# Optimization experiments

Hardware: AMD Instinct MI355X
Metric: run time of the kernel (lower is better)

The kernel has to match this reference:

```python
"""Hybrid diffusion / flow-matching backbone trunk over latent tokens with an un-noised context prefix.

DEPTH interleaved layers; layer i uses token mixer (i mod 4):
  0: multi-head latent attention (low-rank compressed KV, decoupled 2-D axial rotary key)
  1: bidirectional S5 diagonal complex state-space layer (64 groups x 16 channels, 64-dim states) + GLU
  2: 2-D neighbourhood attention (8 x 16 clamped window) with per-head relative position bias
  3: grouped-query attention with QK-norm and 2-D axial rotary positions, 128-query blocks
Each layer is followed by a dense SwiGLU FFN. Every sub-layer is pre-RMSNorm + adaLN
(shift, scale, gate from SiLU(c) for latent tokens, from SiLU(c_ctx) for context tokens).
Context tokens pass through the same weights, read only context tokens; latent tokens read
all context tokens plus their latent keys in one softmax (or start their scans from the
final context state of the same direction).

Inputs: x (BATCH, SEQ, D_MODEL), c (BATCH, D_MODEL), ctx (BATCH, CTX_LEN, D_MODEL),
c_ctx (D_MODEL,), per-layer weights. Output: latent stream (BATCH, SEQ, D_MODEL).
"""
import math
import jax
import jax.numpy as jnp
from jax import lax

D_MODEL = 1024
BATCH = 32
SEQ = 2048
DEPTH = 4

GRID_W = 64
CTX_LEN = 256
N_MIXERS = 4
EPS = 1e-6
ROPE_THETA = 10000.0
Q_BLOCK = 128
NEG_INF = -1e30

MLA_HEADS = 16
MLA_NOPE = 64
MLA_ROPE = 32
MLA_QK = MLA_NOPE + MLA_ROPE
MLA_V = 64
MLA_Q_LORA = 384
MLA_KV_LORA = 256

S5_GROUP = 16
S5_GROUPS = D_MODEL // S5_GROUP
S5_STATE = 64
S5_DT_MIN = 1e-3
S5_DT_MAX = 1e-1

NA_HEADS = 16
NA_HEAD_DIM = D_MODEL // NA_HEADS
NA_WIN_H = 8
NA_WIN_W = 16

GQA_HEADS = 8
GQA_KV_HEADS = 2
GQA_HEAD_DIM = D_MODEL // GQA_HEADS

FFN_HIDDEN = -(-(8 * D_MODEL) // (3 * 256)) * 256


def rmsnorm(x, g):
    xf = x.astype(jnp.float32)
    y = xf * lax.rsqrt(jnp.mean(xf * xf, axis=-1, keepdims=True) + EPS)
    return (y * g.astype(jnp.float32)).astype(x.dtype)


def modulate(x, g, shift, scale):
    return rmsnorm(x, g) * (1 + scale) + shift


def ada_terms(cvec, w, b):
    m = jax.nn.silu(cvec) @ w + b
    return jnp.split(m[..., None, :], 6, axis=-1)


def swiglu(h, w_in, w_out):
    a, b = jnp.split(h @ w_in, 2, axis=-1)
    return (jax.nn.silu(a) * b) @ w_out


def axial_rope_tables(n_tokens, rot_dim):
    t = jnp.arange(n_tokens, dtype=jnp.int32)
    axis_dim = rot_dim // 2
    inv_freq = ROPE_THETA ** (-jnp.arange(0, axis_dim, 2, dtype=jnp.float32) / axis_dim)

    def table(pos):
        ang = pos.astype(jnp.float32)[:, None] * inv_freq[None, :]
        return jnp.cos(ang), jnp.sin(ang)

    return table(t // GRID_W), table(t % GRID_W)


def rotate_pairs(x, cos, sin):
    d2 = x.shape[-1] // 2
    x1, x2 = x[..., :d2], x[..., d2:]
    c, s = cos[:, None, :], sin[:, None, :]
    return jnp.concatenate([x1 * c - x2 * s, x1 * s + x2 * c], axis=-1).astype(x.dtype)


def apply_axial_rope(x, tables):
    (cos_r, sin_r), (cos_c, sin_c) = tables
    half = x.shape[-1] // 2
    return jnp.concatenate([rotate_pairs(x[..., :half], cos_r, sin_r),
                            rotate_pairs(x[..., half:], cos_c, sin_c)], axis=-1)


def ctx_attention(q, k, v):
    B, C, H, dk = q.shape
    Hk = k.shape[2]
    qg = q.reshape(B, C, Hk, H // Hk, dk)
    s = jnp.einsum('bqkgd,bnkd->bkgqn', qg, k).astype(jnp.float32) * (dk ** -0.5)
    p = jax.nn.softmax(s, axis=-1).astype(v.dtype)
    o = jnp.einsum('bkgqn,bnkd->bqkgd', p, v)
    return o.reshape(B, C, H, v.shape[-1])


def latent_attention(q, kc, vc, kl, vl):
    B, S, H, dk = q.shape
    Hk = kl.shape[2]
    G = H // Hk
    dv = vl.shape[-1]
    k = jnp.concatenate([kc, kl], axis=1)
    v = jnp.concatenate([vc, vl], axis=1)
    nb = S // Q_BLOCK
    qb = q.reshape(B, nb, Q_BLOCK, Hk, G, dk).transpose(1, 0, 2, 3, 4, 5)
    scale = dk ** -0.5

    def one_block(qi):
        s = jnp.einsum('bqkgd,bnkd->bkgqn', qi, k).astype(jnp.float32) * scale
        p = jax.nn.softmax(s, axis=-1).astype(v.dtype)
        return jnp.einsum('bkgqn,bnkd->bqkgd', p, v)

    o = lax.map(one_block, qb)
    return o.transpose(1, 0, 2, 3, 4, 5).reshape(B, S, H, dv)


def qk_normed_qkv(h, w_qkv, n_q, n_kv, dh, g_qn, g_kn, tables, need_q):
    B, L, _ = h.shape
    q_cols = n_q * dh
    if need_q:
        z = h @ w_qkv
        q = rmsnorm(z[..., :q_cols].reshape(B, L, n_q, dh), g_qn)
        kv = z[..., q_cols:]
    else:
        q = None
        kv = h @ w_qkv[:, q_cols:]
    k = rmsnorm(kv[..., :n_kv * dh].reshape(B, L, n_kv, dh), g_kn)
    v = kv[..., n_kv * dh:].reshape(B, L, n_kv, dh)
    if tables is not None:
        k = apply_axial_rope(k, tables)
        if need_q:
            q = apply_axial_rope(q, tables)
    return q, k, v


def mla_queries(h, w_in, g_q, w_uq, g_qn, tables):
    B, L, _ = h.shape
    cq = rmsnorm(h @ w_in[:, :MLA_Q_LORA], g_q)
    q = rmsnorm((cq @ w_uq).reshape(B, L, MLA_HEADS, MLA_QK), g_qn)
    if tables is not None:
        q = jnp.concatenate([q[..., :MLA_NOPE], apply_axial_rope(q[..., MLA_NOPE:], tables)], axis=-1)
    return q


def mla_keys_values(h, w_in, g_kv, w_ukv, g_kn, tables):
    B, L, _ = h.shape
    z = h @ w_in[:, MLA_Q_LORA:]
    ckv = rmsnorm(z[..., :MLA_KV_LORA], g_kv)
    k_rope = jnp.broadcast_to(z[..., None, MLA_KV_LORA:], (B, L, MLA_HEADS, MLA_ROPE))
    kv = (ckv @ w_ukv).reshape(B, L, MLA_HEADS, MLA_NOPE + MLA_V)
    k = rmsnorm(jnp.concatenate([kv[..., :MLA_NOPE], k_rope], axis=-1), g_kn)
    if tables is not None:
        k = jnp.concatenate([k[..., :MLA_NOPE], apply_axial_rope(k[..., MLA_NOPE:], tables)], axis=-1)
    return k, kv[..., MLA_NOPE:]


def mla_mixer(hc, hl, w_in, g_q, g_kv, w_uq, w_ukv, g_qn, g_kn, w_o, tables, ctx_out):
    B, S, _ = hl.shape
    kc, vc = mla_keys_values(hc, w_in, g_kv, w_ukv, g_kn, None)
    kl, vl = mla_keys_values(hl, w_in, g_kv, w_ukv, g_kn, tables)
    ql = mla_queries(hl, w_in, g_q, w_uq, g_qn, tables)
    yl = latent_attention(ql, kc, vc, kl, vl).reshape(B, S, MLA_HEADS * MLA_V) @ w_o
    yc = None
    if ctx_out:
        qc = mla_queries(hc, w_in, g_q, w_uq, g_qn, None)
        yc = ctx_attention(qc, kc, vc).reshape(B, hc.shape[1], MLA_HEADS * MLA_V) @ w_o
    return yc, yl


def s5_discretise(a_re, a_im, log_dt, b_re, b_im):
    f32 = jnp.float32
    a_re, a_im = a_re.astype(f32), a_im.astype(f32)
    b_re, b_im = b_re.astype(f32), b_im.astype(f32)
    dt = jnp.exp(log_dt.astype(f32))[:, None]
    mag = jnp.exp(dt * a_re)
    ab_re = mag * jnp.cos(dt * a_im)
    ab_im = mag * jnp.sin(dt * a_im)
    den = a_re * a_re + a_im * a_im
    nr = ab_re - 1.0
    f_re = (nr * a_re + ab_im * a_im) / den
    f_im = (ab_im * a_re - nr * a_im) / den
    bb_re = f_re[..., None] * b_re - f_im[..., None] * b_im
    bb_im = f_re[..., None] * b_im + f_im[..., None] * b_re
    return ab_re, ab_im, bb_re, bb_im


def complex_affine_combine(e1, e2):
    a1r, a1i, b1r, b1i = e1
    a2r, a2i, b2r, b2i = e2
    return (a2r * a1r - a2i * a1i, a2r * a1i + a2i * a1r,
            a2r * b1r - a2i * b1i + b2r, a2r * b1i + a2i * b1r + b2i)


def s5_scan(ab_re, ab_im, bu_re, bu_im, reverse):
    L = bu_re.shape[1]
    a_re = jnp.broadcast_to(ab_re, (1, L) + ab_re.shape)
    a_im = jnp.broadcast_to(ab_im, (1, L) + ab_im.shape)
    _, _, h_re, h_im = lax.associative_scan(complex_affine_combine, (a_re, a_im, bu_re, bu_im),
                                            reverse=reverse, axis=1)
    return h_re, h_im


def s5_drive(u, bb_re, bb_im):
    return (jnp.einsum('blgc,gpc->blgp', u, bb_re), jnp.einsum('blgc,gpc->blgp', u, bb_im))


def s5_readout(h_re, h_im, c_re, c_im):
    return jnp.einsum('blgp,gcp->blgc', h_re, c_re) - jnp.einsum('blgp,gcp->blgc', h_im, c_im)


def s5_glu(y, w_glu):
    g = jax.nn.gelu(y)
    a, b = jnp.split(g @ w_glu, 2, axis=-1)
    return a * jax.nn.sigmoid(b)


def s5_mixer(hc, hl, a_re, a_im, log_dt, b_re, b_im, c_re, c_im, d_skip, w_glu, ctx_out):
    f32 = jnp.float32
    B, S, D = hl.shape
    C = hc.shape[1]
    uc = hc.astype(f32).reshape(B, C, S5_GROUPS, S5_GROUP)
    ul = hl.astype(f32).reshape(B, S, S5_GROUPS, S5_GROUP)
    yl = d_skip.astype(f32) * hl.astype(f32)
    yc = d_skip.astype(f32) * hc.astype(f32) if ctx_out else None
    for direction in range(2):
        reverse = direction == 1
        ab_re, ab_im, bb_re, bb_im = s5_discretise(a_re[direction], a_im[direction], log_dt[direction],
                                                   b_re[direction], b_im[direction])
        cr, ci = c_re[direction].astype(f32), c_im[direction].astype(f32)
        bc_re, bc_im = s5_drive(uc, bb_re, bb_im)
        sc_re, sc_im = s5_scan(ab_re, ab_im, bc_re, bc_im, reverse)
        edge_c = 0 if reverse else C - 1
        h0_re, h0_im = sc_re[:, edge_c], sc_im[:, edge_c]
        bl_re, bl_im = s5_drive(ul, bb_re, bb_im)
        edge_l = S - 1 if reverse else 0
        bl_re = bl_re.at[:, edge_l].add(ab_re * h0_re - ab_im * h0_im)
        bl_im = bl_im.at[:, edge_l].add(ab_re * h0_im + ab_im * h0_re)
        sl_re, sl_im = s5_scan(ab_re, ab_im, bl_re, bl_im, reverse)
        yl = yl + s5_readout(sl_re, sl_im, cr, ci).reshape(B, S, D)
        if ctx_out:
            yc = yc + s5_readout(sc_re, sc_im, cr, ci).reshape(B, C, D)
    out_l = s5_glu(yl.astype(hl.dtype), w_glu)
    out_c = s5_glu(yc.astype(hc.dtype), w_glu) if ctx_out else None
    return out_c, out_l


def na_mixer(hc, hl, w_qkv, g_qn, g_kn, rpb, w_o, ctx_out):
    B, S, _ = hl.shape
    rows = S // GRID_W
    kh = min(NA_WIN_H, rows)
    qc, kc, vc = qk_normed_qkv(hc, w_qkv, NA_HEADS, NA_HEADS, NA_HEAD_DIM, g_qn, g_kn, None, ctx_out)
    ql, kl, vl = qk_normed_qkv(hl, w_qkv, NA_HEADS, NA_HEADS, NA_HEAD_DIM, g_qn, g_kn, None, True)
    grid = (B, rows, GRID_W, NA_HEADS, NA_HEAD_DIM)
    q_grid, k_grid, v_grid = ql.reshape(grid), kl.reshape(grid), vl.reshape(grid)
    j = jnp.arange(GRID_W)
    col_start = jnp.clip(j - NA_WIN_W // 2, 0, GRID_W - NA_WIN_W)
    col_ok = (j[None, :] >= col_start[:, None]) & (j[None, :] < col_start[:, None] + NA_WIN_W)
    col_idx = jnp.clip(j[None, :] - j[:, None] + NA_WIN_W - 1, 0, 2 * NA_WIN_W - 2)
    key_ok = jnp.broadcast_to(col_ok[:, None, :], (GRID_W, kh, GRID_W)).reshape(GRID_W, kh * GRID_W)
    scale = NA_HEAD_DIM ** -0.5
    n_ctx = kc.shape[1]

    def one_row(i):
        r0 = jnp.clip(i - kh // 2, 0, rows - kh)
        kb = lax.dynamic_slice_in_dim(k_grid, r0, kh, axis=1).reshape(B, kh * GRID_W, NA_HEADS, NA_HEAD_DIM)
        vb = lax.dynamic_slice_in_dim(v_grid, r0, kh, axis=1).reshape(B, kh * GRID_W, NA_HEADS, NA_HEAD_DIM)
        qi = lax.dynamic_index_in_dim(q_grid, i, axis=1, keepdims=False)
        row_idx = r0 + jnp.arange(kh) - i + NA_WIN_H - 1
        bias = rpb[:, row_idx][:, :, col_idx]
        bias = bias.transpose(0, 2, 1, 3).reshape(NA_HEADS, GRID_W, kh * GRID_W).astype(jnp.float32)
        s_lat = jnp.einsum('bqhd,bkhd->bhqk', qi, kb).astype(jnp.float32) * scale + bias
        s_lat = jnp.where(key_ok, s_lat, NEG_INF)
        s_ctx = jnp.einsum('bqhd,bkhd->bhqk', qi, kc).astype(jnp.float32) * scale
        p = jax.nn.softmax(jnp.concatenate([s_ctx, s_lat], axis=-1), axis=-1).astype(vb.dtype)
        return (jnp.einsum('bhqk,bkhd->bqhd', p[..., :n_ctx], vc)
                + jnp.einsum('bhqk,bkhd->bqhd', p[..., n_ctx:], vb))

    o = lax.map(one_row, jnp.arange(rows))
    yl = o.transpose(1, 0, 2, 3, 4).reshape(B, S, NA_HEADS * NA_HEAD_DIM) @ w_o
    yc = None
    if ctx_out:
        yc = ctx_attention(qc, kc, vc).reshape(B, n_ctx, NA_HEADS * NA_HEAD_DIM) @ w_o
    return yc, yl


def gqa_mixer(hc, hl, w_qkv, g_qn, g_kn, w_o, tables, ctx_out):
    B, S, _ = hl.shape
    qc, kc, vc = qk_normed_qkv(hc, w_qkv, GQA_HEADS, GQA_KV_HEADS, GQA_HEAD_DIM, g_qn, g_kn, None, ctx_out)
    ql, kl, vl = qk_normed_qkv(hl, w_qkv, GQA_HEADS, GQA_KV_HEADS, GQA_HEAD_DIM, g_qn, g_kn, tables, True)
    yl = latent_attention(ql, kc, vc, kl, vl).reshape(B, S, GQA_HEADS * GQA_HEAD_DIM) @ w_o
    yc = None
    if ctx_out:
        yc = ctx_attention(qc, kc, vc).reshape(B, hc.shape[1], GQA_HEADS * GQA_HEAD_DIM) @ w_o
    return yc, yl


def setup_inputs(seed: int = 0) -> dict:
    key = jax.random.key(seed)
    keys = jax.random.split(key, 64)
    counter = iter(range(64))
    f32 = jnp.float32
    D = D_MODEL
    G, P, CG = S5_GROUPS, S5_STATE, S5_GROUP
    nA, nB, nC, nD = (len(range(k, DEPTH, N_MIXERS)) for k in range(N_MIXERS))

    def nrm(shape, scale):
        return scale * jax.random.normal(keys[next(counter)], shape, f32)

    def gain(shape):
        return 1.0 + nrm(shape, 0.05)

    n_idx = jnp.arange(S5_STATE, dtype=f32)
    return {
        'x': nrm((BATCH, SEQ, D), 1.0),
        'c': nrm((BATCH, D), 1.0),
        'ctx': nrm((BATCH, CTX_LEN, D), 1.0),
        'c_ctx': nrm((D,), 1.0),
        'ada_w': nrm((DEPTH, D, 6 * D), 0.5 * D ** -0.5),
        'ada_b': nrm((DEPTH, 6 * D), 0.02),
        'norm_mix': gain((DEPTH, D)),
        'norm_ffn': gain((DEPTH, D)),
        'ffn_w_in': nrm((DEPTH, D, 2 * FFN_HIDDEN), D ** -0.5),
        'ffn_w_out': nrm((DEPTH, FFN_HIDDEN, D), FFN_HIDDEN ** -0.5),
        'mla_w_in': nrm((nA, D, MLA_Q_LORA + MLA_KV_LORA + MLA_ROPE), D ** -0.5),
        'mla_g_q': gain((nA, MLA_Q_LORA)),
        'mla_g_kv': gain((nA, MLA_KV_LORA)),
        'mla_w_uq': nrm((nA, MLA_Q_LORA, MLA_HEADS * MLA_QK), MLA_Q_LORA ** -0.5),
        'mla_w_ukv': nrm((nA, MLA_KV_LORA, MLA_HEADS * (MLA_NOPE + MLA_V)), MLA_KV_LORA ** -0.5),
        'mla_g_qn': gain((nA, MLA_QK)),
        'mla_g_kn': gain((nA, MLA_QK)),
        'mla_w_o': nrm((nA, MLA_HEADS * MLA_V, D), (MLA_HEADS * MLA_V) ** -0.5),
        's5_a_re': -0.5 + nrm((nB, 2, G, P), 0.01),
        's5_a_im': jnp.pi * n_idx + nrm((nB, 2, G, P), 0.01),
        's5_log_dt': jax.random.uniform(keys[next(counter)], (nB, 2, G), f32,
                                        math.log(S5_DT_MIN), math.log(S5_DT_MAX)),
        's5_b_re': nrm((nB, 2, G, P, CG), (2 * CG) ** -0.5),
        's5_b_im': nrm((nB, 2, G, P, CG), (2 * CG) ** -0.5),
        's5_c_re': nrm((nB, 2, G, CG, P), P ** -0.5),
        's5_c_im': nrm((nB, 2, G, CG, P), P ** -0.5),
        's5_d': nrm((nB, D), 0.5),
        's5_w_glu': nrm((nB, D, 2 * D), D ** -0.5),
        'na_w_qkv': nrm((nC, D, 3 * NA_HEADS * NA_HEAD_DIM), D ** -0.5),
        'na_g_qn': gain((nC, NA_HEAD_DIM)),
        'na_g_kn': gain((nC, NA_HEAD_DIM)),
        'na_rpb': nrm((nC, NA_HEADS, 2 * NA_WIN_H - 1, 2 * NA_WIN_W - 1), 0.1),
        'na_w_o': nrm((nC, NA_HEADS * NA_HEAD_DIM, D), (NA_HEADS * NA_HEAD_DIM) ** -0.5),
        'gqa_w_qkv': nrm((nD, D, (GQA_HEADS + 2 * GQA_KV_HEADS) * GQA_HEAD_DIM), D ** -0.5),
        'gqa_g_qn': gain((nD, GQA_HEAD_DIM)),
        'gqa_g_kn': gain((nD, GQA_HEAD_DIM)),
        'gqa_w_o': nrm((nD, GQA_HEADS * GQA_HEAD_DIM, D), (GQA_HEADS * GQA_HEAD_DIM) ** -0.5),
    }


def reference(x, c, ctx, c_ctx, ada_w, ada_b, norm_mix, norm_ffn, ffn_w_in, ffn_w_out,
              mla_w_in, mla_g_q, mla_g_kv, mla_w_uq, mla_w_ukv, mla_g_qn, mla_g_kn, mla_w_o,
              s5_a_re, s5_a_im, s5_log_dt, s5_b_re, s5_b_im, s5_c_re, s5_c_im, s5_d, s5_w_glu,
              na_w_qkv, na_g_qn, na_g_kn, na_rpb, na_w_o,
              gqa_w_qkv, gqa_g_qn, gqa_g_kn, gqa_w_o):
    S = x.shape[1]
    mla_tables = axial_rope_tables(S, MLA_ROPE)
    gqa_tables = axial_rope_tables(S, GQA_HEAD_DIM)
    xl, xc = x, ctx
    for i in range(DEPTH):
        kind, j = i % N_MIXERS, i // N_MIXERS
        ctx_out = i < DEPTH - 1
        sh_l, sc_l, gt_l, sh2_l, sc2_l, gt2_l = ada_terms(c, ada_w[i], ada_b[i])
        sh_c, sc_c, gt_c, sh2_c, sc2_c, gt2_c = ada_terms(c_ctx, ada_w[i], ada_b[i])
        hl = modulate(xl, norm_mix[i], sh_l, sc_l)
        hc = modulate(xc, norm_mix[i], sh_c, sc_c)
        if kind == 0:
            yc, yl = mla_mixer(hc, hl, mla_w_in[j], mla_g_q[j], mla_g_kv[j], mla_w_uq[j], mla_w_ukv[j],
                               mla_g_qn[j], mla_g_kn[j], mla_w_o[j], mla_tables, ctx_out)
        elif kind == 1:
            yc, yl = s5_mixer(hc, hl, s5_a_re[j], s5_a_im[j], s5_log_dt[j], s5_b_re[j], s5_b_im[j],
                              s5_c_re[j], s5_c_im[j], s5_d[j], s5_w_glu[j], ctx_out)
        elif kind == 2:
            yc, yl = na_mixer(hc, hl, na_w_qkv[j], na_g_qn[j], na_g_kn[j], na_rpb[j], na_w_o[j], ctx_out)
        else:
            yc, yl = gqa_mixer(hc, hl, gqa_w_qkv[j], gqa_g_qn[j], gqa_g_kn[j], gqa_w_o[j], gqa_tables, ctx_out)
        xl = xl + gt_l * yl
        xl = xl + gt2_l * swiglu(modulate(xl, norm_ffn[i], sh2_l, sc2_l), ffn_w_in[i], ffn_w_out[i])
        if ctx_out:
            xc = xc + gt_c * yc
            xc = xc + gt2_c * swiglu(modulate(xc, norm_ffn[i], sh2_c, sc2_c), ffn_w_in[i], ffn_w_out[i])
    return xl
```

## Files before the change

### kernel.hip

```cpp
#include <hip/hip_runtime.h>
#include <hip/hip_cooperative_groups.h>
#include <cstdio>
#include <cstring>
namespace cg = cooperative_groups;

#define DI __device__ __forceinline__
#define LAS __attribute__((address_space(3)))
typedef unsigned short bf16_t;
typedef short bf16x8 __attribute__((ext_vector_type(8)));
typedef short s16x4 __attribute__((ext_vector_type(4)));
typedef float f32x4 __attribute__((ext_vector_type(4)));
typedef float f32x16 __attribute__((ext_vector_type(16)));
typedef unsigned u32x4 __attribute__((ext_vector_type(4)));
typedef unsigned u32x2 __attribute__((ext_vector_type(2)));
typedef __bf16 bf2_t __attribute__((ext_vector_type(2)));
typedef float f2_t __attribute__((ext_vector_type(2)));

constexpr int NB = 32, SEQ = 2048, CTXL = 256, TT = 2304, NR = NB * TT, DM = 1024, FH = 2816;
constexpr float EPS = 1e-6f, LOG2E = 1.4426950408889634f, L2_10000 = 13.287712379549449f;
constexpr int LDS_BYTES = 131072;

enum { I_X, I_C, I_CTX, I_CCTX, I_ADAW, I_ADAB, I_NMIX, I_NFFN, I_FWIN, I_FWOUT,
       I_MWIN, I_MGQ, I_MGKV, I_MWUQ, I_MWUKV, I_MGQN, I_MGKN, I_MWO,
       I_SARE, I_SAIM, I_SLDT, I_SBRE, I_SBIM, I_SCRE, I_SCIM, I_SD, I_SWGLU,
       I_NWQKV, I_NGQN, I_NGKN, I_NRPB, I_NWO, I_GWQKV, I_GGQN, I_GGKN, I_GWO, N_IN };

constexpr size_t SZ_WFI = (size_t)5632 * 1024 * 2, SZ_WFO = (size_t)1024 * 2816 * 2;
constexpr size_t OFF_WFI = 0;
constexpr size_t OFF_WFO = OFF_WFI + 4 * SZ_WFI;
constexpr size_t OFF_WMI = OFF_WFO + 4 * SZ_WFO;
constexpr size_t OFF_WUQ = OFF_WMI + (size_t)768 * 1024 * 2;
constexpr size_t OFF_WUKV = OFF_WUQ + (size_t)1536 * 384 * 2;
constexpr size_t OFF_WMO = OFF_WUKV + (size_t)2048 * 256 * 2;
constexpr size_t OFF_WGLU = OFF_WMO + (size_t)1024 * 1024 * 2;
constexpr size_t OFF_WNQ = OFF_WGLU + (size_t)2048 * 1024 * 2;
constexpr size_t OFF_WNO = OFF_WNQ + (size_t)3072 * 1024 * 2;
constexpr size_t OFF_WGQ = OFF_WNO + (size_t)1024 * 1024 * 2;
constexpr size_t OFF_WGO = OFF_WGQ + (size_t)1536 * 1024 * 2;
constexpr size_t OFF_ADA = OFF_WGO + (size_t)1024 * 1024 * 2;
constexpr size_t OFF_XC = OFF_ADA + (size_t)4 * 33 * 6144 * 4;
constexpr size_t OFF_HB = OFF_XC + (size_t)NB * CTXL * 1024 * 4;
constexpr size_t OFF_BIG = OFF_HB + (size_t)NR * 1024 * 2;
constexpr size_t OFF_KV = OFF_BIG;
constexpr size_t OFF_QB = OFF_KV + (size_t)NR * 2560 * 2;
constexpr size_t OFF_CQN = OFF_QB + (size_t)NR * 1536 * 2;
constexpr size_t OFF_CKVN = OFF_CQN + (size_t)NR * 384 * 2;
constexpr size_t OFF_KR = OFF_CKVN + (size_t)NR * 256 * 2;
constexpr size_t WS_NEED = OFF_KR + (size_t)NR * 32 * 2;

struct Params {
    const float* in[N_IN];
    float* out;
    unsigned char* ws;
    int ph_lo, ph_hi;
};

DI unsigned pk_bf16(float a, float b) { f2_t v = {a, b}; bf2_t r = __builtin_convertvector(v, bf2_t); return __builtin_bit_cast(unsigned, r); }
DI float bf_lo(unsigned u) { return __uint_as_float(u << 16); }
DI float bf_hi(unsigned u) { return __uint_as_float(u & 0xffff0000u); }
DI float wsum(float v) {
#pragma unroll
    for (int o = 32; o > 0; o >>= 1) v += __shfl_xor(v, o);
    return v;
}
DI int otid() { int t = threadIdx.x; asm volatile("" : "+v"(t)); return t; }
DI int obid() { int b = blockIdx.x; asm volatile("" : "+s"(b)); return b; }
DI int clampi(int v, int lo, int hi) { return v < lo ? lo : (v > hi ? hi : v); }
DI float fexp2(float x) { return __builtin_amdgcn_exp2f(x); }
DI float frcp(float x) { return __builtin_amdgcn_rcpf(x); }
DI float silu_f(float a) { return a * frcp(1.f + __expf(-a)); }
DI float sigmoid_f(float a) { return frcp(1.f + __expf(-a)); }
DI float gelu_tanh(float y) {
    const float z = 0.7978845608028654f * (y + 0.044715f * y * y * y);
    const float t = 1.f - 2.f * frcp(__expf(2.f * z) + 1.f);
    return 0.5f * y * (1.f + t);
}
DI void unpack8(const u32x4 u, float* f) {
#pragma unroll
    for (int i = 0; i < 4; ++i) { f[2 * i] = bf_lo(u[i]); f[2 * i + 1] = bf_hi(u[i]); }
}
DI u32x4 pack8(const float* f) { return (u32x4){pk_bf16(f[0], f[1]), pk_bf16(f[2], f[3]), pk_bf16(f[4], f[5]), pk_bf16(f[6], f[7])}; }

namespace pg8 {
constexpr int BM = 256, BK = 64, HALF = 128, HTB = HALF * BK * 2, NXCD = 8, WGM = 8;
DI int lds_byte(int r, int c) { const int st = (r >> 4) * 2 + (c >> 5), rr = r & 15, cc = c & 31, ob = rr * 64 + cc * 2; return st * 1024 + (ob ^ (((ob >> 9) & 1) << 5)); }
DI void stage_rc(int b, int& R, int& C) { const int st = b / 1024, sb = b % 1024, swz = sb ^ (((sb >> 9) & 1) << 5); R = (st >> 1) * 16 + swz / 64; C = (st & 1) * 32 + (swz % 64) / 2; }
DI int perm32(int rho) { const int n = rho >> 4, i = rho & 15; return 8 * (i >> 2) + 4 * n + (i & 3); }
struct Unit { int pm, pn; };
struct Gemm { const bf16_t* A; const bf16_t* Bt; int M, N, K; };
struct Order {
    int nM, nN, nwg, G, c, skip;
    DI void init(int N, int G_, int c_, int skipctx) { skip = skipctx; nM = skipctx ? 256 : 288; nN = N / BM; nwg = nM * nN; G = G_; c = c_; }
    DI bool next(int i, Unit& u) const {
        const long L = (long)i * G + c; if (L >= nwg) return false;
        int wgid = (int)L; { const int q = nwg / NXCD, r = nwg % NXCD, xcd = wgid % NXCD, off = wgid / NXCD; wgid = (xcd < r ? xcd * (q + 1) : r * (q + 1) + (xcd - r) * q) + off; }
        const int nig = WGM * nN, gid = wgid / nig, fm = gid * WGM, gsz = (nM - fm) < WGM ? (nM - fm) : WGM;
        int pm = fm + ((wgid % nig) % gsz); u.pn = (wgid % nig) / gsz;
        if (skip) pm = pm + (pm >> 3) + 1;
        u.pm = pm; return true;
    }
};

DI float* tile_res_base(float* lat, float* xc, int pm) { const int bb = pm / 9, sub = pm - bb * 9; return sub == 0 ? xc + ((size_t)bb * CTXL << 10) : lat + ((size_t)(bb * SEQ + (sub - 1) * 256) << 10); }
DI int tile_ada_row(int pm) { const int bb = pm / 9, sub = pm - bb * 9; return sub == 0 ? 32 : bb; }

struct EpiStore {
    static constexpr bool PERM = true;
    bf16_t* O; int ldc; int remap;
    DI void operator()(const f32x4 (&acc)[2][2][4][2], const Unit& u, int wr, int wc, int fr, int fq) const {
        const int row0 = u.pm * BM + wr * 64 + fr, col0 = u.pn * BM + wc * 32 + 8 * fq;
#pragma unroll
        for (int ai = 0; ai < 2; ++ai)
#pragma unroll
            for (int m = 0; m < 4; ++m) {
                bf16_t* rowp = O + (size_t)(row0 + ai * HALF + m * 16) * ldc;
#pragma unroll
                for (int bj = 0; bj < 2; ++bj) {
                    const int c = col0 + bj * HALF; const int cc = remap ? (c >> 7) * 160 + (c & 127) : c;
                    const f32x4 v0 = acc[ai][bj][m][0], v1 = acc[ai][bj][m][1];
                    *(u32x4*)(rowp + cc) = (u32x4){pk_bf16(v0[0], v0[1]), pk_bf16(v0[2], v0[3]), pk_bf16(v1[0], v1[1]), pk_bf16(v1[2], v1[3])};
                }
            }
    }
};
struct EpiSwiglu {
    static constexpr bool PERM = true;
    bf16_t* O; int ldc;
    DI void operator()(const f32x4 (&acc)[2][2][4][2], const Unit& u, int wr, int wc, int fr, int fq) const {
        const int row0 = u.pm * BM + wr * 64 + fr, col0 = u.pn * HALF + wc * 32 + 8 * fq;
#pragma unroll
        for (int ai = 0; ai < 2; ++ai)
#pragma unroll
            for (int m = 0; m < 4; ++m) {
                float v[8];
#pragma unroll
                for (int n = 0; n < 2; ++n)
#pragma unroll
                    for (int i = 0; i < 4; ++i) v[n * 4 + i] = silu_f(acc[ai][0][m][n][i]) * acc[ai][1][m][n][i];
                *(u32x4*)(O + (size_t)(row0 + ai * HALF + m * 16) * ldc + col0) = pack8(v);
            }
    }
};
struct EpiGluRes {
    static constexpr bool PERM = true;
    float* lat; float* xc; const float* ada; int gidx;
    DI void operator()(const f32x4 (&acc)[2][2][4][2], const Unit& u, int wr, int wc, int fr, int fq) const {
        float* base = tile_res_base(lat, xc, u.pm);
        const float* gate = ada + (size_t)tile_ada_row(u.pm) * 6144 + gidx * 1024;
        const int col0 = u.pn * HALF + wc * 32 + 8 * fq;
        const f32x4 g0 = *(const f32x4*)(gate + col0), g1 = *(const f32x4*)(gate + col0 + 4);
#pragma unroll
        for (int ai = 0; ai < 2; ++ai)
#pragma unroll
            for (int m = 0; m < 4; ++m) {
                float* rp = base + ((size_t)(ai * HALF + wr * 64 + m * 16 + fr) << 10) + col0;
                f32x4 x0 = *(f32x4*)rp, x1 = *(f32x4*)(rp + 4);
#pragma unroll
                for (int i = 0; i < 4; ++i) {
                    x0[i] += g0[i] * (acc[ai][0][m][0][i] * sigmoid_f(acc[ai][1][m][0][i]));
                    x1[i] += g1[i] * (acc[ai][0][m][1][i] * sigmoid_f(acc[ai][1][m][1][i]));
                }
                *(f32x4*)rp = x0; *(f32x4*)(rp + 4) = x1;
            }
    }
};
struct EpiRes {
    static constexpr bool PERM = false;
    float* lat; float* xc; const float* ada; int gidx;
    DI void operator()(const f32x4 (&acc)[2][2][4][2], const Unit& u, int wr, int wc, int fr, int fq) const {
        float* base = tile_res_base(lat, xc, u.pm);
        const float* gate = ada + (size_t)tile_ada_row(u.pm) * 6144 + gidx * 1024;
        const int col0 = u.pn * BM + wc * 32 + 4 * fq;
        f32x4 gv[2][2];
#pragma unroll
        for (int bj = 0; bj < 2; ++bj)
#pragma unroll
            for (int n = 0; n < 2; ++n) gv[bj][n] = *(const f32x4*)(gate + col0 + bj * HALF + n * 16);
#pragma unroll
        for (int ai = 0; ai < 2; ++ai)
#pragma unroll
            for (int m = 0; m < 4; ++m) {
                float* rp = base + ((size_t)(ai * HALF + wr * 64 + m * 16 + fr) << 10) + col0;
#pragma unroll
                for (int bj = 0; bj < 2; ++bj)
#pragma unroll
                    for (int n = 0; n < 2; ++n) {
                        f32x4 x = *(f32x4*)(rp + bj * HALF + n * 16);
                        x += gv[bj][n] * acc[ai][bj][m][n];
                        *(f32x4*)(rp + bj * HALF + n * 16) = x;
                    }
            }
    }
};

template <class Epi>
DI void gemm_phase(LAS unsigned char* lds, const Gemm g, const Order& S, const Epi& E) {
    const int TIDX = otid(); const int BIDX = obid(); (void)TIDX; (void)BIDX;
    const int tid = TIDX, wid = __builtin_amdgcn_readfirstlane(tid >> 6), lane = tid & 63, wr = wid >> 2, wc = wid & 3, fr = lane & 15, fq = lane >> 4;
    const int K = g.K, nt = K / BK;
    unsigned voffA[2], voffB[2];
#pragma unroll
    for (int i = 0; i < 2; ++i) { int R, C; stage_rc(tid * 16 + i * 8192, R, C); const int Rb = Epi::PERM ? ((R & ~31) + perm32(R & 31)) : R;
        voffA[i] = (unsigned)(R * K + C) * 2u; voffB[i] = (unsigned)(Rb * K + C) * 2u; }
    const size_t kstep = (size_t)(BK * 2);
    const size_t hstep = (size_t)HALF * K * 2;
    const size_t tstep = 2 * hstep;
    const unsigned ldsw = (unsigned)wid * 1024u;
    const int aoff = lds_byte(wr * 64 + fr, fq * 8), boff = lds_byte(wc * 32 + fr, fq * 8);
#define PG8_SA(b, h) (((b) * 2 + (h)) * HTB)
#define PG8_SB(b, h) ((4 + (b) * 2 + (h)) * HTB)
#define PG8_STAGE(bufoff, gbase, voff) do { _Pragma("unroll") for (int _i = 0; _i < 2; ++_i) \
        __builtin_amdgcn_global_load_lds((const unsigned*)((const char*)(gbase) + (voff)[_i]), (LAS unsigned*)(lds + (bufoff) + ldsw + _i * 8192), 16, 0, 0); } while (0)
#define PG8_LDA(dst, b, h) do { _Pragma("unroll") for (int m = 0; m < 4; ++m) _Pragma("unroll") for (int k = 0; k < 2; ++k) dst[m][k] = *(const LAS bf16x8*)(lds + PG8_SA(b, h) + aoff + m * 2048 + k * 1024); } while (0)
#define PG8_LDB(dst, b, h) do { _Pragma("unroll") for (int n = 0; n < 2; ++n) _Pragma("unroll") for (int k = 0; k < 2; ++k) dst[n][k] = *(const LAS bf16x8*)(lds + PG8_SB(b, h) + boff + n * 2048 + k * 1024); } while (0)
#define PG8_MMA(ai, bj, At, Bt) do { __builtin_amdgcn_s_setprio(1); _Pragma("unroll") for (int m = 0; m < 4; ++m) _Pragma("unroll") for (int n = 0; n < 2; ++n) _Pragma("unroll") for (int k = 0; k < 2; ++k) \
        acc[ai][bj][m][n] = __builtin_amdgcn_mfma_f32_16x16x32_bf16(Bt[n][k], At[m][k], acc[ai][bj][m][n], 0, 0, 0); __builtin_amdgcn_s_setprio(0); } while (0)
#define PG8_WAIT_V(n) asm volatile("s_waitcnt vmcnt(" #n ")" ::: "memory")
#define PG8_WAIT_L(n) asm volatile("s_waitcnt lgkmcnt(" #n ")" ::: "memory")
#define PG8_BAR __builtin_amdgcn_s_barrier()
#define PG8_SCHED __builtin_amdgcn_sched_barrier(0)
    Unit cur, nxt; int ui = 0;
    if (!S.next(0, cur)) return;
    f32x4 acc[2][2][4][2];
#pragma unroll
    for (int a = 0; a < 2; ++a)
#pragma unroll
        for (int b = 0; b < 2; ++b)
#pragma unroll
            for (int m = 0; m < 4; ++m)
#pragma unroll
                for (int n = 0; n < 2; ++n) acc[a][b][m][n] = (f32x4){0.f, 0.f, 0.f, 0.f};
    bf16x8 At[4][2], B0[2][2], B1[2][2];
    const char* cA = (const char*)g.A + (size_t)cur.pm * tstep; const char* cB = (const char*)g.Bt + (size_t)cur.pn * tstep;
    PG8_STAGE(PG8_SB(0, 0), cB, voffB); PG8_STAGE(PG8_SA(0, 0), cA, voffA); PG8_STAGE(PG8_SB(0, 1), cB + hstep, voffB); PG8_STAGE(PG8_SA(0, 1), cA + hstep, voffA);
    if (wr == 1) PG8_BAR;
    PG8_WAIT_V(4); PG8_BAR;
    PG8_STAGE(PG8_SB(1, 0), cB + kstep, voffB); PG8_STAGE(PG8_SA(1, 0), cA + kstep, voffA); PG8_STAGE(PG8_SB(1, 1), cB + hstep + kstep, voffB);
    PG8_WAIT_V(6); PG8_BAR;
    for (;;) {
        const bool has_next = S.next(ui + 1, nxt);
        const char* nA = has_next ? (const char*)g.A + (size_t)nxt.pm * tstep : cA; const char* nB = has_next ? (const char*)g.Bt + (size_t)nxt.pn * tstep : cB;
        for (int t = 0; t < nt; t += 2) {
            const bool last = (t == nt - 2);
            const char* a1 = cA + (size_t)(t + 1) * kstep;
            const char* a2 = last ? nA : cA + (size_t)(t + 2) * kstep; const char* b2 = last ? nB : cB + (size_t)(t + 2) * kstep;
            const char* a3 = a2 + kstep; const char* b3 = b2 + kstep;
            PG8_LDB(B0, 0, 0); PG8_SCHED; PG8_LDA(At, 0, 0); PG8_STAGE(PG8_SA(1, 1), a1 + hstep, voffA);
            PG8_WAIT_L(8); PG8_BAR; PG8_WAIT_L(0); PG8_MMA(0, 0, At, B0); PG8_BAR; PG8_SCHED;
            PG8_LDB(B1, 0, 1); PG8_STAGE(PG8_SB(0, 0), b2, voffB);
            PG8_BAR; PG8_WAIT_L(0); PG8_MMA(0, 1, At, B1); PG8_BAR;
            PG8_LDA(At, 0, 1); PG8_STAGE(PG8_SA(0, 0), a2, voffA);
            PG8_BAR; PG8_WAIT_L(0); PG8_MMA(1, 0, At, B0); PG8_BAR; PG8_SCHED;
            PG8_STAGE(PG8_SB(0, 1), b2 + hstep, voffB);
            PG8_WAIT_V(6); PG8_BAR; PG8_MMA(1, 1, At, B1); PG8_BAR;
            PG8_LDB(B0, 1, 0); PG8_SCHED; PG8_LDA(At, 1, 0); PG8_STAGE(PG8_SA(0, 1), a2 + hstep, voffA);
            PG8_WAIT_L(8); PG8_BAR; PG8_WAIT_L(0); PG8_MMA(0, 0, At, B0); PG8_BAR; PG8_SCHED;
            PG8_LDB(B1, 1, 1); PG8_STAGE(PG8_SB(1, 0), b3, voffB);
            PG8_BAR; PG8_WAIT_L(0); PG8_MMA(0, 1, At, B1); PG8_BAR;
            PG8_LDA(At, 1, 1); PG8_STAGE(PG8_SA(1, 0), a3, voffA);
            PG8_BAR; PG8_WAIT_L(0); PG8_MMA(1, 0, At, B0); PG8_BAR; PG8_SCHED;
            PG8_STAGE(PG8_SB(1, 1), b3 + hstep, voffB);
            PG8_WAIT_V(6); PG8_BAR; PG8_MMA(1, 1, At, B1); PG8_BAR;
        }
        E(acc, cur, wr, wc, fr, fq);
        if (!has_next) break;
#pragma unroll
        for (int a = 0; a < 2; ++a)
#pragma unroll
            for (int b = 0; b < 2; ++b)
#pragma unroll
                for (int m = 0; m < 4; ++m)
#pragma unroll
                    for (int n = 0; n < 2; ++n) acc[a][b][m][n] = (f32x4){0.f, 0.f, 0.f, 0.f};
        cur = nxt; cA = nA; cB = nB; ++ui;
    }
    PG8_WAIT_V(0);
    if (wr == 0) PG8_BAR;
    PG8_BAR;
#undef PG8_SA
#undef PG8_SB
#undef PG8_STAGE
#undef PG8_LDA
#undef PG8_LDB
#undef PG8_MMA
#undef PG8_WAIT_V
#undef PG8_WAIT_L
#undef PG8_BAR
#undef PG8_SCHED
}
}

template <class Epi>
DI void run_gemm(LAS unsigned char* lds, const bf16_t* A, const bf16_t* Bt, int N, int K, int skipctx, const Epi& E) {
    const int BIDX = obid();
    pg8::Order S; S.init(N, (int)gridDim.x, BIDX, skipctx);
    pg8::Gemm g{A, Bt, NR, N, K};
    pg8::gemm_phase<Epi>(lds, g, S, E);
}

struct WDesc { const float* src; bf16_t* dst; int K, N, Nout, half; };
DI void prep_weight(LAS float* tile, const WDesc w) {
    const int TIDX = otid(); const int BIDX = obid(); (void)TIDX; (void)BIDX;
    const int tid = TIDX;
    const int ntk = w.K / 64, ntn = w.Nout / 64;
    for (int tidx = BIDX; tidx < ntk * ntn; tidx += gridDim.x) {
        const int kt = tidx % ntk, nt = tidx / ntk;
        const int n0 = nt * 64;
        int scol = n0;
        if (w.half) { const int t256 = n0 >> 8, ww = n0 & 255; scol = (ww >= 128 ? w.half : 0) + t256 * 128 + (ww & 127); }
        const int c4 = (tid & 15) * 4;
#pragma unroll
        for (int rr = 0; rr < 2; ++rr) {
            const int r = (tid >> 4) + rr * 32;
            f32x4 v = (f32x4){0.f, 0.f, 0.f, 0.f};
            if (scol + c4 < w.N) v = *(const f32x4*)(w.src + (size_t)(kt * 64 + r) * w.N + scol + c4);
#pragma unroll
            for (int i = 0; i < 4; ++i) tile[r * 65 + c4 + i] = v[i];
        }
        __syncthreads();
        {
            const int n = tid >> 3, kc = (tid & 7) * 8;
            float f[8];
#pragma unroll
            for (int i = 0; i < 8; ++i) f[i] = tile[(kc + i) * 65 + n];
            *(u32x4*)(w.dst + (size_t)(n0 + n) * w.K + kt * 64 + kc) = pack8(f);
        }
        __syncthreads();
    }
}

DI void ada_phase(const Params& p, float* ADA) {
    const int TIDX = otid(); const int BIDX = obid(); (void)TIDX; (void)BIDX;
    const int wave = __builtin_amdgcn_readfirstlane(TIDX >> 6), lane = TIDX & 63;
    const int gw = BIDX * 8 + wave, nw = gridDim.x * 8;
    const int v = lane < 33 ? lane : 32;
    const float* cv = v < 32 ? p.in[I_C] + v * 1024 : p.in[I_CCTX];
    for (int item = gw; item < 4 * 384; item += nw) {
        const int layer = item / 384, n0 = (item - layer * 384) * 16;
        const float* W = p.in[I_ADAW] + (size_t)layer * 1024 * 6144 + n0;
        float acc[16];
#pragma unroll
        for (int n = 0; n < 16; ++n) acc[n] = 0.f;
        for (int k0 = 0; k0 < 1024; k0 += 8) {
            float s[8];
            const f32x4 c0 = *(const f32x4*)(cv + k0), c1 = *(const f32x4*)(cv + k0 + 4);
#pragma unroll
            for (int i = 0; i < 4; ++i) { s[i] = silu_f(c0[i]); s[4 + i] = silu_f(c1[i]); }
#pragma unroll
            for (int kk = 0; kk < 8; ++kk) {
                const float* wr_ = W + (size_t)(k0 + kk) * 6144;
#pragma unroll
                for (int n = 0; n < 16; ++n) acc[n] += s[kk] * wr_[n];
            }
        }
        if (lane < 33) {
            float* o = ADA + ((size_t)layer * 33 + lane) * 6144 + n0;
            const float* bb = p.in[I_ADAB] + layer * 6144 + n0;
#pragma unroll
            for (int n = 0; n < 16; ++n) o[n] = acc[n] + bb[n];
        }
    }
}

DI void norm_phase(const float* lat_in, const float* ctx_in, float* lat_out, float* ctx_out, bool copy, const float* g,
                   const float* ada, int shidx, bf16_t* H, bool skipctx) {
    const int TIDX = otid(); const int BIDX = obid(); (void)TIDX; (void)BIDX;
    const int wave = TIDX >> 6, lane = TIDX & 63;
    for (int row = BIDX * 8 + wave; row < NR; row += gridDim.x * 8) {
        const int b = row / TT, t = row - b * TT;
        if (skipctx && t < CTXL) continue;
        const size_t ro = t < CTXL ? ((size_t)(b * CTXL + t) << 10) : ((size_t)(b * SEQ + t - CTXL) << 10);
        const float* src = (t < CTXL ? ctx_in : lat_in) + ro;
        const float* sh = ada + (size_t)(t < CTXL ? 32 : b) * 6144 + shidx * 1024;
        const float* sc = sh + 1024;
        f32x4 a[4];
        a[0] = *(const f32x4*)(src + lane * 8); a[1] = *(const f32x4*)(src + lane * 8 + 4);
        a[2] = *(const f32x4*)(src + 512 + lane * 8); a[3] = *(const f32x4*)(src + 512 + lane * 8 + 4);
        float ss = 0.f;
#pragma unroll
        for (int i = 0; i < 4; ++i)
#pragma unroll
            for (int j = 0; j < 4; ++j) ss += a[i][j] * a[i][j];
        ss = wsum(ss);
        const float r = rsqrtf(ss * (1.f / 1024.f) + EPS);
        if (copy) {
            float* dst = (t < CTXL ? ctx_out : lat_out) + ro;
            *(f32x4*)(dst + lane * 8) = a[0]; *(f32x4*)(dst + lane * 8 + 4) = a[1];
            *(f32x4*)(dst + 512 + lane * 8) = a[2]; *(f32x4*)(dst + 512 + lane * 8 + 4) = a[3];
        }
#pragma unroll
        for (int hf = 0; hf < 2; ++hf) {
            const int c0 = hf * 512 + lane * 8;
            float y[8];
#pragma unroll
            for (int q = 0; q < 2; ++q) {
                const f32x4 gv = *(const f32x4*)(g + c0 + q * 4), sv = *(const f32x4*)(sc + c0 + q * 4), hv = *(const f32x4*)(sh + c0 + q * 4);
#pragma unroll
                for (int j = 0; j < 4; ++j) y[q * 4 + j] = a[hf * 2 + q][j] * r * gv[j] * (1.f + sv[j]) + hv[j];
            }
            *(u32x4*)(H + ((size_t)row << 10) + c0) = pack8(y);
        }
    }
}

DI void mla_r1(const bf16_t* Z, bf16_t* CQN, bf16_t* CKVN, bf16_t* KR, const float* gq, const float* gkv) {
    const int TIDX = otid(); const int BIDX = obid(); (void)TIDX; (void)BIDX;
    const int wave = TIDX >> 6, lane = TIDX & 63;
    for (int row = BIDX * 8 + wave; row < NR; row += gridDim.x * 8) {
        const bf16_t* z = Z + (size_t)row * 768;
        float q[6], kv[4];
#pragma unroll
        for (int i = 0; i < 3; ++i) { const unsigned u = *(const unsigned*)(z + lane * 6 + 2 * i); q[2 * i] = bf_lo(u); q[2 * i + 1] = bf_hi(u); }
        { const u32x2 u = *(const u32x2*)(z + 384 + lane * 4); kv[0] = bf_lo(u[0]); kv[1] = bf_hi(u[0]); kv[2] = bf_lo(u[1]); kv[3] = bf_hi(u[1]); }
        unsigned kr = 0;
        if (lane < 16) kr = *(const unsigned*)(z + 640 + lane * 2);
        float sq = 0.f, sk = 0.f;
#pragma unroll
        for (int i = 0; i < 6; ++i) sq += q[i] * q[i];
#pragma unroll
        for (int i = 0; i < 4; ++i) sk += kv[i] * kv[i];
        sq = wsum(sq); sk = wsum(sk);
        const float rq = rsqrtf(sq * (1.f / 384.f) + EPS), rk = rsqrtf(sk * (1.f / 256.f) + EPS);
#pragma unroll
        for (int i = 0; i < 3; ++i) {
            const int c = lane * 6 + 2 * i;
            *(unsigned*)(CQN + (size_t)row * 384 + c) = pk_bf16(q[2 * i] * rq * gq[c], q[2 * i + 1] * rq * gq[c + 1]);
        }
        { const int c = lane * 4;
          *(u32x2*)(CKVN + (size_t)row * 256 + c) = (u32x2){pk_bf16(kv[0] * rk * gkv[c], kv[1] * rk * gkv[c + 1]), pk_bf16(kv[2] * rk * gkv[c + 2], kv[3] * rk * gkv[c + 3])}; }
        if (lane < 16) *(unsigned*)(KR + (size_t)row * 32 + lane * 2) = kr;
    }
}

DI void mla_rope8(float* v, int sub, int s) {
    const float pos = (float)((sub < 2) ? (s >> 6) : (s & 63));
    const bool isx2 = sub & 1;
#pragma unroll
    for (int i = 0; i < 8; ++i) {
        const float other = __shfl_xor(v[i], 1);
        const float ang = pos * fexp2(-(float)i * (L2_10000 / 8.f));
        const float c = __cosf(ang), sn = __sinf(ang);
        v[i] = isx2 ? (other * sn + v[i] * c) : (v[i] * c - other * sn);
    }
}

DI void mla_r2(bf16_t* QB, bf16_t* KV, const bf16_t* KR, const float* gqn, const float* gkn) {
    const int TIDX = otid(); const int BIDX = obid(); (void)TIDX; (void)BIDX;
    const int wave = TIDX >> 6, lane = TIDX & 63, hd = lane >> 2, sub = lane & 3;
    for (int row = BIDX * 8 + wave; row < NR; row += gridDim.x * 8) {
        const int b = row / TT, t = row - b * TT; const bool latent = t >= CTXL; const int s = t - CTXL;
        bf16_t* qp = QB + (size_t)row * 1536 + hd * 96;
        bf16_t* kp = KV + (size_t)row * 2560 + hd * 160;
        const u32x4 q0 = *(const u32x4*)(qp + sub * 16), q1 = *(const u32x4*)(qp + sub * 16 + 8), q2 = *(const u32x4*)(qp + 64 + sub * 8);
        const u32x4 k0 = *(const u32x4*)(kp + sub * 16), k1 = *(const u32x4*)(kp + sub * 16 + 8);
        const u32x4 v0 = *(const u32x4*)(kp + 64 + sub * 16), v1 = *(const u32x4*)(kp + 64 + sub * 16 + 8);
        const u32x4 k2 = *(const u32x4*)(KR + (size_t)row * 32 + sub * 8);
        asm volatile("s_waitcnt vmcnt(0)" ::: "memory");
        float qn[16], qr[8], kn[16], kr[8];
        unpack8(q0, qn); unpack8(q1, qn + 8); unpack8(q2, qr);
        unpack8(k0, kn); unpack8(k1, kn + 8); unpack8(k2, kr);
        float sq = 0.f, sk = 0.f;
#pragma unroll
        for (int i = 0; i < 16; ++i) { sq += qn[i] * qn[i]; sk += kn[i] * kn[i]; }
#pragma unroll
        for (int i = 0; i < 8; ++i) { sq += qr[i] * qr[i]; sk += kr[i] * kr[i]; }
        sq += __shfl_xor(sq, 1); sq += __shfl_xor(sq, 2);
        sk += __shfl_xor(sk, 1); sk += __shfl_xor(sk, 2);
        const float rq = rsqrtf(sq * (1.f / 96.f) + EPS), rk = rsqrtf(sk * (1.f / 96.f) + EPS);
#pragma unroll
        for (int i = 0; i < 16; ++i) { qn[i] *= rq * gqn[sub * 16 + i]; kn[i] *= rk * gkn[sub * 16 + i]; }
#pragma unroll
        for (int i = 0; i < 8; ++i) { qr[i] *= rq * gqn[64 + sub * 8 + i]; kr[i] *= rk * gkn[64 + sub * 8 + i]; }
        if (latent) { mla_rope8(qr, sub, s); mla_rope8(kr, sub, s); }
        *(u32x4*)(qp + sub * 16) = pack8(qn); *(u32x4*)(qp + sub * 16 + 8) = pack8(qn + 8); *(u32x4*)(qp + 64 + sub * 8) = pack8(qr);
        *(u32x4*)(kp + sub * 16) = pack8(kn); *(u32x4*)(kp + sub * 16 + 8) = pack8(kn + 8); *(u32x4*)(kp + 64 + sub * 8) = pack8(kr);
        *(u32x4*)(kp + 96 + sub * 16) = v0; *(u32x4*)(kp + 96 + sub * 16 + 8) = v1;
    }
}

template <int HD, int LPH, int ROPE>
DI void headnorm_phase(bf16_t* X, int stride, int nq, int koff, int nk, const float* gq, const float* gk) {
    const int TIDX = otid(); const int BIDX = obid(); (void)TIDX; (void)BIDX;
    constexpr int HPP = 64 / LPH;
    const int wave = TIDX >> 6, lane = TIDX & 63, sub = lane % LPH, hl = lane / LPH;
    for (int row = BIDX * 8 + wave; row < NR; row += gridDim.x * 8) {
        const int b = row / TT, t = row - b * TT; const bool latent = t >= CTXL; const int s = t - CTXL;
        for (int pass = 0; pass < 2; ++pass) {
            const int nh = pass ? nk : nq, base = pass ? koff : 0; const float* g = pass ? gk : gq;
            for (int h0 = 0; h0 < nh; h0 += HPP) {
                const int hd = h0 + hl; const bool act = hd < nh;
                bf16_t* ptr = X + (size_t)row * stride + base + hd * HD + sub * 16;
                u32x4 u0 = (u32x4){0, 0, 0, 0}, u1 = (u32x4){0, 0, 0, 0};
                if (act) { u0 = *(const u32x4*)ptr; u1 = *(const u32x4*)(ptr + 8); }
                float v[16]; unpack8(u0, v); unpack8(u1, v + 8);
                float ss = 0.f;
#pragma unroll
                for (int i = 0; i < 16; ++i) ss += v[i] * v[i];
#pragma unroll
                for (int o = 1; o < LPH; o <<= 1) ss += __shfl_xor(ss, o);
                const float rr = rsqrtf(ss * (1.f / HD) + EPS);
#pragma unroll
                for (int i = 0; i < 16; ++i) v[i] *= rr * g[sub * 16 + i];
                if (ROPE) {
                    if (latent) {
                        const int axis = sub >> 2; const bool isx2 = (sub >> 1) & 1;
                        const float pos = (float)(axis ? (s & 63) : (s >> 6));
#pragma unroll
                        for (int i = 0; i < 16; ++i) {
                            const float other = __shfl_xor(v[i], 2);
                            const int fi = (sub & 1) * 16 + i;
                            const float ang = pos * fexp2(-(float)fi * (L2_10000 / 32.f));
                            const float c = __cosf(ang), sn = __sinf(ang);
                            v[i] = isx2 ? (other * sn + v[i] * c) : (v[i] * c - other * sn);
                        }
                    }
                }
                if (act) { *(u32x4*)ptr = pack8(v); *(u32x4*)(ptr + 8) = pack8(v + 8); }
            }
        }
    }
}

struct AttnArgs { const bf16_t* Q; const bf16_t* K; const bf16_t* V; bf16_t* O; int qs, qh, ks, kh, vs, vh, nheads, gshift, ctx_out; const float* rpb; float sc; };

template <int DK, int DV, int NA>
DI void attn_phase(LAS unsigned char* lds, const AttnArgs a) {
    const int TIDX = otid(); const int BIDX = obid(); (void)TIDX; (void)BIDX;
    constexpr int KROW = DK * 2 + 16, VROW = DV * 2 + 16;
    constexpr int KBUF = 64 * KROW, VBUF = 64 * VROW;
    constexpr int OFFK = 0, OFFV = 2 * KBUF, OFFR = OFFV + 2 * VBUF;
    constexpr int KCH = DK / 8, VCH = DV / 8, NKC = 64 * KCH, NVC = 64 * VCH;
    constexpr int KPT = (NKC + 511) / 512, VPT = (NVC + 511) / 512;
    const int tid = TIDX, wave = __builtin_amdgcn_readfirstlane(tid >> 6), lane = tid & 63, r = lane & 31, hh = lane >> 5;
    const int i16 = lane & 15, tq = i16 >> 2, tp = i16 & 3, blk = (lane >> 4) & 1;
    const int nlat = NB * a.nheads * 8, ntot = nlat + (a.ctx_out ? NB * a.nheads : 0);
    LAS float* rpbL = (LAS float*)(lds + OFFR);
    for (int item = BIDX; item < ntot; item += gridDim.x) {
        int b, h, qb = 0; const bool isctx = item >= nlat;
        if (!isctx) { qb = item & 7; const int bh = item >> 3; h = bh % a.nheads; b = bh / a.nheads; }
        else { const int bh = item - nlat; h = bh % a.nheads; b = bh / a.nheads; }
        const int hk = h >> a.gshift;
        const size_t rb = (size_t)b * TT;
        const bf16_t* Kb = a.K + hk * a.kh; const bf16_t* Vb = a.V + hk * a.vh;
        int ntiles = isctx ? 4 : 36, rlo = 0, wi = 0, wr0 = 0, c0 = 0;
        if (NA) {
            if (!isctx) { const int i0 = qb * 4; rlo = clampi(i0 - 4, 0, 24); const int rhi = clampi(i0 - 1, 0, 24) + 8; ntiles = 4 + rhi - rlo;
                wi = i0 + (wave >> 1); wr0 = clampi(wi - 4, 0, 24); c0 = (wave & 1) * 32; }
            if (tid < 465) rpbL[tid] = a.rpb[h * 465 + tid] * LOG2E;
        }
        const size_t qrow = rb + (isctx ? 0 : 256 + qb * 256) + wave * 32 + r;
        bf16x8 qf[DK / 16];
#pragma unroll
        for (int k0 = 0; k0 < DK / 16; ++k0) qf[k0] = *(const bf16x8*)(a.Q + qrow * a.qs + h * a.qh + k0 * 16 + hh * 8);
        u32x4 kreg[KPT], vreg[VPT];
#define ATT_TILE_ROW(j) ((NA && (j) >= 4) ? rb + 256 + (size_t)(rlo + (j) - 4) * 64 : rb + (size_t)(j) * 64)
#define ATT_GLOAD(j) do { const size_t _tr = ATT_TILE_ROW(j); \
        _Pragma("unroll") for (int _i = 0; _i < KPT; ++_i) { const int _c = tid + _i * 512; if (_c < NKC) { const int _row = _c / KCH, _cc = _c - _row * KCH; kreg[_i] = *(const u32x4*)(Kb + (_tr + _row) * a.ks + _cc * 8); } } \
        _Pragma("unroll") for (int _i = 0; _i < VPT; ++_i) { const int _c = tid + _i * 512; if (_c < NVC) { const int _row = _c / VCH, _cc = _c - _row * VCH; vreg[_i] = *(const u32x4*)(Vb + (_tr + _row) * a.vs + _cc * 8); } } } while (0)
#define ATT_LSTORE(buf) do { \
        _Pragma("unroll") for (int _i = 0; _i < KPT; ++_i) { const int _c = tid + _i * 512; if (_c < NKC) { const int _row = _c / KCH, _cc = _c - _row * KCH; *(LAS u32x4*)(lds + OFFK + (buf) * KBUF + _row * KROW + _cc * 16) = kreg[_i]; } } \
        _Pragma("unroll") for (int _i = 0; _i < VPT; ++_i) { const int _c = tid + _i * 512; if (_c < NVC) { const int _row = _c / VCH, _cc = _c - _row * VCH; *(LAS u32x4*)(lds + OFFV + (buf) * VBUF + _row * VROW + _cc * 16) = vreg[_i]; } } } while (0)
        ATT_GLOAD(0); ATT_LSTORE(0);
        __syncthreads();
        f32x16 o[DV / 32];
#pragma unroll
        for (int d = 0; d < DV / 32; ++d)
#pragma unroll
            for (int i = 0; i < 16; ++i) o[d][i] = 0.f;
        float m_run = -1e30f, lsum = 0.f;
        for (int j = 0; j < ntiles; ++j) {
            const bool more = j + 1 < ntiles;
            if (more) ATT_GLOAD(j + 1);
            bool active = true; int kr = 0;
            if (NA && j >= 4) { kr = rlo + j - 4; active = (kr >= wr0) && (kr < wr0 + 8); }
            if (active) {
                const LAS unsigned char* Kt = lds + OFFK + (j & 1) * KBUF;
                const LAS unsigned char* Vt = lds + OFFV + (j & 1) * VBUF;
                f32x16 s[2];
#pragma unroll
                for (int kb = 0; kb < 2; ++kb) {
#pragma unroll
                    for (int i = 0; i < 16; ++i) s[kb][i] = 0.f;
#pragma unroll
                    for (int k0 = 0; k0 < DK / 16; ++k0) {
                        const bf16x8 kf = *(const LAS bf16x8*)(Kt + (kb * 32 + r) * KROW + k0 * 32 + hh * 16);
                        s[kb] = __builtin_amdgcn_mfma_f32_32x32x16_bf16(kf, qf[k0], s[kb], 0, 0, 0);
                    }
                }
                float mx = m_run;
                if (NA && j >= 4) {
                    const int ri = kr - wi + 7, qj = c0 + r, cs = clampi(qj - 8, 0, 48);
#pragma unroll
                    for (int kb = 0; kb < 2; ++kb)
#pragma unroll
                        for (int i = 0; i < 16; ++i) {
                            const int kj = kb * 32 + (i & 3) + 8 * (i >> 2) + 4 * hh;
                            const bool valid = (kj >= cs) && (kj < cs + 16);
                            const int ci = clampi(kj - qj + 15, 0, 30);
                            const float bias = rpbL[ri * 31 + ci];
                            const float x = valid ? s[kb][i] * a.sc + bias : -1e30f;
                            s[kb][i] = x; mx = fmaxf(mx, x);
                        }
                } else {
#pragma unroll
                    for (int kb = 0; kb < 2; ++kb)
#pragma unroll
                        for (int i = 0; i < 16; ++i) { const float x = s[kb][i] * a.sc; s[kb][i] = x; mx = fmaxf(mx, x); }
                }
                mx = fmaxf(mx, __shfl_xor(mx, 32));
                const float alpha = fexp2(m_run - mx);
                m_run = mx; lsum *= alpha;
#pragma unroll
                for (int d = 0; d < DV / 32; ++d)
#pragma unroll
                    for (int i = 0; i < 16; ++i) o[d][i] *= alpha;
#pragma unroll
                for (int kb = 0; kb < 2; ++kb)
#pragma unroll
                    for (int i = 0; i < 16; ++i) { const float pp = fexp2(s[kb][i] - mx); lsum += pp; s[kb][i] = pp; }
#pragma unroll
                for (int kb = 0; kb < 2; ++kb)
#pragma unroll
                    for (int st = 0; st < 2; ++st) {
                        const u32x4 pu = (u32x4){pk_bf16(s[kb][8 * st], s[kb][8 * st + 1]), pk_bf16(s[kb][8 * st + 2], s[kb][8 * st + 3]),
                                                 pk_bf16(s[kb][8 * st + 4], s[kb][8 * st + 5]), pk_bf16(s[kb][8 * st + 6], s[kb][8 * st + 7])};
                        const bf16x8 pf = __builtin_bit_cast(bf16x8, pu);
#pragma unroll
                        for (int d = 0; d < DV / 32; ++d) {
                            const LAS unsigned char* ad = Vt + (kb * 32 + 16 * st + 4 * hh + tq) * VROW + (d * 32 + 16 * blk + 4 * tp) * 2;
                            const s16x4 lo = __builtin_amdgcn_ds_read_tr16_b64_v4i16((LAS s16x4*)ad);
                            const s16x4 hi = __builtin_amdgcn_ds_read_tr16_b64_v4i16((LAS s16x4*)(ad + 8 * VROW));
                            const bf16x8 vf = __builtin_shufflevector(lo, hi, 0, 1, 2, 3, 4, 5, 6, 7);
                            o[d] = __builtin_amdgcn_mfma_f32_32x32x16_bf16(vf, pf, o[d], 0, 0, 0);
                        }
                    }
            }
            if (more) ATT_LSTORE((j + 1) & 1);
            __syncthreads();
        }
        lsum += __shfl_xor(lsum, 32);
        const float inv = frcp(lsum);
        bf16_t* orow = a.O + (qrow << 10) + h * DV;
#pragma unroll
        for (int d = 0; d < DV / 32; ++d)
#pragma unroll
            for (int g = 0; g < 4; ++g)
                *(u32x2*)(orow + d * 32 + 8 * g + 4 * hh) = (u32x2){pk_bf16(o[d][4 * g] * inv, o[d][4 * g + 1] * inv), pk_bf16(o[d][4 * g + 2] * inv, o[d][4 * g + 3] * inv)};
#undef ATT_TILE_ROW
#undef ATT_GLOAD
#undef ATT_LSTORE
    }
}

DI void s5_scan_phase(LAS unsigned char* lds, const Params& p, const bf16_t* H, float* YF, float* YB) {
    const int TIDX = otid(); const int BIDX = obid(); (void)TIDX; (void)BIDX;
    const int wave = __builtin_amdgcn_readfirstlane(TIDX >> 6), lane = TIDX & 63;
    LAS float* BU = (LAS float*)(lds + wave * 12800);
    LAS bf16_t* Hh = (LAS bf16_t*)(lds + wave * 12800 + 8448);
    const int l15 = lane & 15, l4 = lane >> 4;
    for (int item = BIDX * 8 + wave; item < NB * 2 * 64; item += gridDim.x * 8) {
        const int g = item & 63, dir = (item >> 6) & 1, b = item >> 7;
        const int pg = dir * 64 + g;
        const float dt = __expf(p.in[I_SLDT][pg]);
        const float* are = p.in[I_SARE] + pg * 64; const float* aim = p.in[I_SAIM] + pg * 64;
        float abr, abi;
        { const float ar = are[lane], ai = aim[lane]; const float mag = __expf(dt * ar); abr = mag * __cosf(dt * ai); abi = mag * __sinf(dt * ai); }
        bf16x8 bfr[8], cfr[4];
#pragma unroll
        for (int nt = 0; nt < 8; ++nt) {
            const int st = (nt & 3) * 16 + l15;
            const float ar = are[st], ai = aim[st]; const float mag = __expf(dt * ar);
            const float er = mag * __cosf(dt * ai), ei = mag * __sinf(dt * ai);
            const float den = ar * ar + ai * ai, nr = er - 1.f;
            const float fre = (nr * ar + ei * ai) / den, fim = (ei * ar - nr * ai) / den;
            float bb[8];
#pragma unroll
            for (int j = 0; j < 8; ++j) bb[j] = 0.f;
            if (lane < 32) {
                const float* br = p.in[I_SBRE] + ((size_t)pg * 64 + st) * 16 + l4 * 8; const float* bi = p.in[I_SBIM] + ((size_t)pg * 64 + st) * 16 + l4 * 8;
#pragma unroll
                for (int j = 0; j < 8; ++j) bb[j] = (nt < 4) ? (fre * br[j] - fim * bi[j]) : (fre * bi[j] + fim * br[j]);
            }
            bfr[nt] = __builtin_bit_cast(bf16x8, pack8(bb));
        }
#pragma unroll
        for (int kk = 0; kk < 4; ++kk) {
            const int k = (kk & 1) * 32 + l4 * 8;
            const float* cp = (kk < 2 ? p.in[I_SCRE] : p.in[I_SCIM]) + ((size_t)pg * 16 + l15) * 64 + k;
            float cc[8];
#pragma unroll
            for (int j = 0; j < 8; ++j) cc[j] = (kk < 2) ? cp[j] : -cp[j];
            cfr[kk] = __builtin_bit_cast(bf16x8, pack8(cc));
        }
        float* Y = dir ? YB : YF;
        float hr = 0.f, hi = 0.f;
        for (int j = 0; j < 144; ++j) {
            const int tb = dir ? (j < 16 ? 16 * (15 - j) : 256 + 16 * (143 - j)) : 16 * j;
            const size_t row0 = (size_t)b * TT + tb;
            bf16x8 uf = (bf16x8){0, 0, 0, 0, 0, 0, 0, 0};
            if (lane < 32) uf = *(const bf16x8*)(H + ((row0 + l15) << 10) + g * 16 + l4 * 8);
#pragma unroll
            for (int nt = 0; nt < 8; ++nt) {
                const f32x4 acc = __builtin_amdgcn_mfma_f32_16x16x32_bf16(uf, bfr[nt], (f32x4){0.f, 0.f, 0.f, 0.f}, 0, 0, 0);
#pragma unroll
                for (int i = 0; i < 4; ++i) BU[(l4 * 4 + i) * 132 + nt * 16 + l15] = acc[i];
            }
            float bur[16], bui[16];
#pragma unroll
            for (int tt = 0; tt < 16; ++tt) { bur[tt] = BU[tt * 132 + lane]; bui[tt] = BU[tt * 132 + 64 + lane]; }
#pragma unroll
            for (int tt = 0; tt < 16; ++tt) {
                const int tok = dir ? 15 - tt : tt;
                const float br_ = dir ? bur[15 - tt] : bur[tt], bi_ = dir ? bui[15 - tt] : bui[tt];
                const float nhr = abr * hr - abi * hi + br_, nhi = abr * hi + abi * hr + bi_;
                hr = nhr; hi = nhi;
                const unsigned pr = pk_bf16(hr, hi);
                Hh[tok * 136 + lane] = (bf16_t)(pr & 0xffffu); Hh[tok * 136 + 64 + lane] = (bf16_t)(pr >> 16);
            }
            f32x4 ya = (f32x4){0.f, 0.f, 0.f, 0.f};
#pragma unroll
            for (int kk = 0; kk < 4; ++kk) {
                const bf16x8 af = *(const LAS bf16x8*)(Hh + l15 * 136 + kk * 32 + l4 * 8);
                ya = __builtin_amdgcn_mfma_f32_16x16x32_bf16(af, cfr[kk], ya, 0, 0, 0);
            }
#pragma unroll
            for (int i = 0; i < 4; ++i) Y[((row0 + l4 * 4 + i) << 10) + g * 16 + l15] = ya[i];
        }
    }
}

DI void s5_combine(bf16_t* H, const float* YF, const float* YB, const float* dsk) {
    const int TIDX = otid(); const int BIDX = obid(); (void)TIDX; (void)BIDX;
    const int wave = TIDX >> 6, lane = TIDX & 63;
    for (int row = BIDX * 8 + wave; row < NR; row += gridDim.x * 8) {
#pragma unroll
        for (int hf = 0; hf < 2; ++hf) {
            const int c0 = hf * 512 + lane * 8; const size_t o = ((size_t)row << 10) + c0;
            float h[8]; unpack8(*(const u32x4*)(H + o), h);
            float y[8];
#pragma unroll
            for (int q = 0; q < 2; ++q) {
                const f32x4 f = *(const f32x4*)(YF + o + q * 4), bk = *(const f32x4*)(YB + o + q * 4), d = *(const f32x4*)(dsk + c0 + q * 4);
#pragma unroll
                for (int j = 0; j < 4; ++j) y[q * 4 + j] = gelu_tanh(d[j] * h[q * 4 + j] + f[j] + bk[j]);
            }
            *(u32x4*)(H + o) = pack8(y);
        }
    }
}

__global__ void __launch_bounds__(512, 2) mega(const Params p) {
    extern __shared__ __attribute__((aligned(16))) unsigned char shm[];
    LAS unsigned char* lds = (LAS unsigned char*)shm;
    cg::grid_group grid = cg::this_grid();
    unsigned char* ws = p.ws;
    float* ADA = (float*)(ws + OFF_ADA);
    float* XC = (float*)(ws + OFF_XC);
    bf16_t* HB = (bf16_t*)(ws + OFF_HB);
    float* LAT = p.out;
    int pid = 0;
#define PH_BEGIN if (pid >= p.ph_lo && pid < p.ph_hi) {
#define PH_END if (pid + 1 < p.ph_hi) grid.sync(); } ++pid;

    PH_BEGIN
    {
        LAS float* tile = (LAS float*)lds;
        for (int i = 0; i < 4; ++i) {
            prep_weight(tile, WDesc{p.in[I_FWIN] + (size_t)i * 1024 * 5632, (bf16_t*)(ws + OFF_WFI + i * SZ_WFI), 1024, 5632, 5632, 2816});
            prep_weight(tile, WDesc{p.in[I_FWOUT] + (size_t)i * 2816 * 1024, (bf16_t*)(ws + OFF_WFO + i * SZ_WFO), 2816, 1024, 1024, 0});
        }
        prep_weight(tile, WDesc{p.in[I_MWIN], (bf16_t*)(ws + OFF_WMI), 1024, 672, 768, 0});
        prep_weight(tile, WDesc{p.in[I_MWUQ], (bf16_t*)(ws + OFF_WUQ), 384, 1536, 1536, 0});
        prep_weight(tile, WDesc{p.in[I_MWUKV], (bf16_t*)(ws + OFF_WUKV), 256, 2048, 2048, 0});
        prep_weight(tile, WDesc{p.in[I_MWO], (bf16_t*)(ws + OFF_WMO), 1024, 1024, 1024, 0});
        prep_weight(tile, WDesc{p.in[I_SWGLU], (bf16_t*)(ws + OFF_WGLU), 1024, 2048, 2048, 1024});
        prep_weight(tile, WDesc{p.in[I_NWQKV], (bf16_t*)(ws + OFF_WNQ), 1024, 3072, 3072, 0});
        prep_weight(tile, WDesc{p.in[I_NWO], (bf16_t*)(ws + OFF_WNO), 1024, 1024, 1024, 0});
        prep_weight(tile, WDesc{p.in[I_GWQKV], (bf16_t*)(ws + OFF_WGQ), 1024, 1536, 1536, 0});
        prep_weight(tile, WDesc{p.in[I_GWO], (bf16_t*)(ws + OFF_WGO), 1024, 1024, 1024, 0});
        ada_phase(p, ADA);
    }
    PH_END

    for (int layer = 0; layer < 4; ++layer) {
        const float* ada = ADA + (size_t)layer * 33 * 6144;
        const int last = layer == 3;
        PH_BEGIN
        norm_phase(layer == 0 ? p.in[I_X] : LAT, layer == 0 ? p.in[I_CTX] : XC, LAT, XC, layer == 0, p.in[I_NMIX] + layer * 1024, ada, 0, HB, false);
        PH_END
        if (layer == 0) {
            bf16_t* Z = (bf16_t*)(ws + OFF_KV); bf16_t* KV = (bf16_t*)(ws + OFF_KV); bf16_t* QB = (bf16_t*)(ws + OFF_QB);
            bf16_t* CQN = (bf16_t*)(ws + OFF_CQN); bf16_t* CKVN = (bf16_t*)(ws + OFF_CKVN); bf16_t* KR = (bf16_t*)(ws + OFF_KR);
            PH_BEGIN
            run_gemm(lds, HB, (const bf16_t*)(ws + OFF_WMI), 768, 1024, 0, pg8::EpiStore{Z, 768, 0});
            PH_END
            PH_BEGIN
            mla_r1(Z, CQN, CKVN, KR, p.in[I_MGQ], p.in[I_MGKV]);
            PH_END
            PH_BEGIN
            run_gemm(lds, CQN, (const bf16_t*)(ws + OFF_WUQ), 1536, 384, 0, pg8::EpiStore{QB, 1536, 0});
            run_gemm(lds, CKVN, (const bf16_t*)(ws + OFF_WUKV), 2048, 256, 0, pg8::EpiStore{KV, 2560, 1});
            PH_END
            PH_BEGIN
            mla_r2(QB, KV, KR, p.in[I_MGQN], p.in[I_MGKN]);
            PH_END
            PH_BEGIN
            attn_phase<96, 64, 0>(lds, AttnArgs{QB, KV, KV + 96, HB, 1536, 96, 2560, 160, 2560, 160, 16, 0, 1, nullptr, 0.10206207261596575f * LOG2E});
            PH_END
            PH_BEGIN
            run_gemm(lds, HB, (const bf16_t*)(ws + OFF_WMO), 1024, 1024, 0, pg8::EpiRes{LAT, XC, ada, 2});
            PH_END
        } else if (layer == 1) {
            float* YF = (float*)(ws + OFF_BIG); float* YB = YF + (size_t)NR * 1024;
            PH_BEGIN
            s5_scan_phase(lds, p, HB, YF, YB);
            PH_END
            PH_BEGIN
            s5_combine(HB, YF, YB, p.in[I_SD]);
            PH_END
            PH_BEGIN
            run_gemm(lds, HB, (const bf16_t*)(ws + OFF_WGLU), 2048, 1024, 0, pg8::EpiGluRes{LAT, XC, ada, 2});
            PH_END
        } else if (layer == 2) {
            bf16_t* QKV = (bf16_t*)(ws + OFF_BIG);
            PH_BEGIN
            run_gemm(lds, HB, (const bf16_t*)(ws + OFF_WNQ), 3072, 1024, 0, pg8::EpiStore{QKV, 3072, 0});
            PH_END
            PH_BEGIN
            headnorm_phase<64, 4, 0>(QKV, 3072, 16, 1024, 16, p.in[I_NGQN], p.in[I_NGKN]);
            PH_END
            PH_BEGIN
            attn_phase<64, 64, 1>(lds, AttnArgs{QKV, QKV + 1024, QKV + 2048, HB, 3072, 64, 3072, 64, 3072, 64, 16, 0, 1, p.in[I_NRPB], 0.125f * LOG2E});
            PH_END
            PH_BEGIN
            run_gemm(lds, HB, (const bf16_t*)(ws + OFF_WNO), 1024, 1024, 0, pg8::EpiRes{LAT, XC, ada, 2});
            PH_END
        } else {
            bf16_t* QKV = (bf16_t*)(ws + OFF_BIG);
            PH_BEGIN
            run_gemm(lds, HB, (const bf16_t*)(ws + OFF_WGQ), 1536, 1024, 0, pg8::EpiStore{QKV, 1536, 0});
            PH_END
            PH_BEGIN
            headnorm_phase<128, 8, 1>(QKV, 1536, 8, 1024, 2, p.in[I_GGQN], p.in[I_GGKN]);
            PH_END
            PH_BEGIN
            attn_phase<128, 128, 0>(lds, AttnArgs{QKV, QKV + 1024, QKV + 1280, HB, 1536, 128, 1536, 128, 1536, 128, 8, 2, 0, nullptr, 0.08838834764831845f * LOG2E});
            PH_END
            PH_BEGIN
            run_gemm(lds, HB, (const bf16_t*)(ws + OFF_WGO), 1024, 1024, 1, pg8::EpiRes{LAT, XC, ada, 2});
            PH_END
        }
        bf16_t* ACT = (bf16_t*)(ws + OFF_BIG);
        PH_BEGIN
        norm_phase(LAT, XC, LAT, XC, false, p.in[I_NFFN] + layer * 1024, ada, 3, HB, last);
        PH_END
        PH_BEGIN
        run_gemm(lds, HB, (const bf16_t*)(ws + OFF_WFI + layer * SZ_WFI), 5632, 1024, last, pg8::EpiSwiglu{ACT, FH});
        PH_END
        PH_BEGIN
        run_gemm(lds, ACT, (const bf16_t*)(ws + OFF_WFO + layer * SZ_WFO), 1024, 2816, last, pg8::EpiRes{LAT, XC, ada, 5});
        PH_END
    }
}

extern "C" void kernel_launch(void* const* d_in, const int* in_sizes, int n_in, void* d_out, int out_size, void* d_ws, size_t ws_size, hipStream_t stream) {
    static int grid_blocks = 0;
    if (!grid_blocks) {
        hipFuncSetAttribute((const void*)mega, hipFuncAttributeMaxDynamicSharedMemorySize, LDS_BYTES);
        int dev = 0, cus = 0, per_cu = 0;
        hipGetDevice(&dev);
        hipDeviceGetAttribute(&cus, hipDeviceAttributeMultiprocessorCount, dev);
        hipOccupancyMaxActiveBlocksPerMultiprocessor(&per_cu, mega, 512, LDS_BYTES);
        if (per_cu < 1) per_cu = 1;
        grid_blocks = cus * 1;
    }
    if (ws_size < WS_NEED) fprintf(stderr, "workspace too small: %zu < %zu\n", ws_size, (size_t)WS_NEED);
    Params p; memset(&p, 0, sizeof(p));
    for (int i = 0; i < N_IN; ++i) p.in[i] = (const float*)d_in[i];
    p.out = (float*)d_out; p.ws = (unsigned char*)d_ws; p.ph_lo = 0; p.ph_hi = 1000;
    void* args[] = {&p};
    hipError_t e = hipLaunchCooperativeKernel((const void*)mega, dim3(grid_blocks), dim3(512), args, LDS_BYTES, stream);
    if (e != hipSuccess) fprintf(stderr, "cooperative launch failed: %s (grid %d)\n", hipGetErrorString(e), grid_blocks);
}
```

Before: 13.27 ms.

## Fold MLA norms into weights, fuse S5 directions and combine, add XCD barriers

The MLA compressed-latent RMSNorm gains are folded into the up-projection weights, and the per-row rsqrt scaling moves into the later rope pass. This removes the separate normalization phase and its CQN/CKVN/KR buffers, with the up-projection GEMMs reading strided slices of Z through a new lda parameter. The S5 scan now runs both directions in one work item and applies the combine inline, dropping the separate combine phase and the backward fp32 buffer. Some grid-wide syncs are replaced by per-XCD barriers backed by a zeroed workspace counter area, which adds a memset launch and extra LDS.

After: 12.73 ms. 1.04x faster.

```diff
diff --git a/kernel.hip b/kernel.hip
--- a/kernel.hip
+++ b/kernel.hip
@@ -18,7 +18,7 @@
 
 constexpr int NB = 32, SEQ = 2048, CTXL = 256, TT = 2304, NR = NB * TT, DM = 1024, FH = 2816;
 constexpr float EPS = 1e-6f, LOG2E = 1.4426950408889634f, L2_10000 = 13.287712379549449f;
-constexpr int LDS_BYTES = 131072;
+constexpr int LDS_BYTES = 131072 + 64;
 
 enum { I_X, I_C, I_CTX, I_CCTX, I_ADAW, I_ADAB, I_NMIX, I_NFFN, I_FWIN, I_FWOUT,
        I_MWIN, I_MGQ, I_MGKV, I_MWUQ, I_MWUKV, I_MGQN, I_MGKN, I_MWO,
@@ -43,10 +43,9 @@
 constexpr size_t OFF_BIG = OFF_HB + (size_t)NR * 1024 * 2;
 constexpr size_t OFF_KV = OFF_BIG;
 constexpr size_t OFF_QB = OFF_KV + (size_t)NR * 2560 * 2;
-constexpr size_t OFF_CQN = OFF_QB + (size_t)NR * 1536 * 2;
-constexpr size_t OFF_CKVN = OFF_CQN + (size_t)NR * 384 * 2;
-constexpr size_t OFF_KR = OFF_CKVN + (size_t)NR * 256 * 2;
-constexpr size_t WS_NEED = OFF_KR + (size_t)NR * 32 * 2;
+constexpr size_t OFF_Z = OFF_QB + (size_t)NR * 1536 * 2;
+constexpr size_t OFF_BAR = OFF_Z + (size_t)NR * 768 * 2;
+constexpr size_t WS_NEED = OFF_BAR + 16384;
 
 struct Params {
     const float* in[N_IN];
@@ -87,7 +86,7 @@
 DI void stage_rc(int b, int& R, int& C) { const int st = b / 1024, sb = b % 1024, swz = sb ^ (((sb >> 9) & 1) << 5); R = (st >> 1) * 16 + swz / 64; C = (st & 1) * 32 + (swz % 64) / 2; }
 DI int perm32(int rho) { const int n = rho >> 4, i = rho & 15; return 8 * (i >> 2) + 4 * n + (i & 3); }
 struct Unit { int pm, pn; };
-struct Gemm { const bf16_t* A; const bf16_t* Bt; int M, N, K; };
+struct Gemm { const bf16_t* A; const bf16_t* Bt; int M, N, K, lda; };
 struct Order {
     int nM, nN, nwg, G, c, skip;
     DI void init(int N, int G_, int c_, int skipctx) { skip = skipctx; nM = skipctx ? 256 : 288; nN = N / BM; nwg = nM * nN; G = G_; c = c_; }
@@ -201,10 +200,10 @@
     unsigned voffA[2], voffB[2];
 #pragma unroll
     for (int i = 0; i < 2; ++i) { int R, C; stage_rc(tid * 16 + i * 8192, R, C); const int Rb = Epi::PERM ? ((R & ~31) + perm32(R & 31)) : R;
-        voffA[i] = (unsigned)(R * K + C) * 2u; voffB[i] = (unsigned)(Rb * K + C) * 2u; }
+        voffA[i] = (unsigned)(R * g.lda + C) * 2u; voffB[i] = (unsigned)(Rb * K + C) * 2u; }
     const size_t kstep = (size_t)(BK * 2);
-    const size_t hstep = (size_t)HALF * K * 2;
-    const size_t tstep = 2 * hstep;
+    const size_t hstep = (size_t)HALF * K * 2, hstepA = (size_t)HALF * g.lda * 2;
+    const size_t tstep = 2 * hstep, tstepA = 2 * hstepA;
     const unsigned ldsw = (unsigned)wid * 1024u;
     const int aoff = lds_byte(wr * 64 + fr, fq * 8), boff = lds_byte(wc * 32 + fr, fq * 8);
 #define PG8_SA(b, h) (((b) * 2 + (h)) * HTB)
@@ -231,21 +230,21 @@
 #pragma unroll
                 for (int n = 0; n < 2; ++n) acc[a][b][m][n] = (f32x4){0.f, 0.f, 0.f, 0.f};
     bf16x8 At[4][2], B0[2][2], B1[2][2];
-    const char* cA = (const char*)g.A + (size_t)cur.pm * tstep; const char* cB = (const char*)g.Bt + (size_t)cur.pn * tstep;
-    PG8_STAGE(PG8_SB(0, 0), cB, voffB); PG8_STAGE(PG8_SA(0, 0), cA, voffA); PG8_STAGE(PG8_SB(0, 1), cB + hstep, voffB); PG8_STAGE(PG8_SA(0, 1), cA + hstep, voffA);
+    const char* cA = (const char*)g.A + (size_t)cur.pm * tstepA; const char* cB = (const char*)g.Bt + (size_t)cur.pn * tstep;
+    PG8_STAGE(PG8_SB(0, 0), cB, voffB); PG8_STAGE(PG8_SA(0, 0), cA, voffA); PG8_STAGE(PG8_SB(0, 1), cB + hstep, voffB); PG8_STAGE(PG8_SA(0, 1), cA + hstepA, voffA);
     if (wr == 1) PG8_BAR;
     PG8_WAIT_V(4); PG8_BAR;
     PG8_STAGE(PG8_SB(1, 0), cB + kstep, voffB); PG8_STAGE(PG8_SA(1, 0), cA + kstep, voffA); PG8_STAGE(PG8_SB(1, 1), cB + hstep + kstep, voffB);
     PG8_WAIT_V(6); PG8_BAR;
     for (;;) {
         const bool has_next = S.next(ui + 1, nxt);
-        const char* nA = has_next ? (const char*)g.A + (size_t)nxt.pm * tstep : cA; const char* nB = has_next ? (const char*)g.Bt + (size_t)nxt.pn * tstep : cB;
+        const char* nA = has_next ? (const char*)g.A + (size_t)nxt.pm * tstepA : cA; const char* nB = has_next ? (const char*)g.Bt + (size_t)nxt.pn * tstep : cB;
         for (int t = 0; t < nt; t += 2) {
             const bool last = (t == nt - 2);
             const char* a1 = cA + (size_t)(t + 1) * kstep;
             const char* a2 = last ? nA : cA + (size_t)(t + 2) * kstep; const char* b2 = last ? nB : cB + (size_t)(t + 2) * kstep;
             const char* a3 = a2 + kstep; const char* b3 = b2 + kstep;
-            PG8_LDB(B0, 0, 0); PG8_SCHED; PG8_LDA(At, 0, 0); PG8_STAGE(PG8_SA(1, 1), a1 + hstep, voffA);
+            PG8_LDB(B0, 0, 0); PG8_SCHED; PG8_LDA(At, 0, 0); PG8_STAGE(PG8_SA(1, 1), a1 + hstepA, voffA);
             PG8_WAIT_L(8); PG8_BAR; PG8_WAIT_L(0); PG8_MMA(0, 0, At, B0); PG8_BAR; PG8_SCHED;
             PG8_LDB(B1, 0, 1); PG8_STAGE(PG8_SB(0, 0), b2, voffB);
             PG8_BAR; PG8_WAIT_L(0); PG8_MMA(0, 1, At, B1); PG8_BAR;
@@ -253,7 +252,7 @@
             PG8_BAR; PG8_WAIT_L(0); PG8_MMA(1, 0, At, B0); PG8_BAR; PG8_SCHED;
             PG8_STAGE(PG8_SB(0, 1), b2 + hstep, voffB);
             PG8_WAIT_V(6); PG8_BAR; PG8_MMA(1, 1, At, B1); PG8_BAR;
-            PG8_LDB(B0, 1, 0); PG8_SCHED; PG8_LDA(At, 1, 0); PG8_STAGE(PG8_SA(0, 1), a2 + hstep, voffA);
+            PG8_LDB(B0, 1, 0); PG8_SCHED; PG8_LDA(At, 1, 0); PG8_STAGE(PG8_SA(0, 1), a2 + hstepA, voffA);
             PG8_WAIT_L(8); PG8_BAR; PG8_WAIT_L(0); PG8_MMA(0, 0, At, B0); PG8_BAR; PG8_SCHED;
             PG8_LDB(B1, 1, 1); PG8_STAGE(PG8_SB(1, 0), b3, voffB);
             PG8_BAR; PG8_WAIT_L(0); PG8_MMA(0, 1, At, B1); PG8_BAR;
@@ -291,14 +290,14 @@
 }
 
 template <class Epi>
-DI void run_gemm(LAS unsigned char* lds, const bf16_t* A, const bf16_t* Bt, int N, int K, int skipctx, const Epi& E) {
+DI void run_gemm(LAS unsigned char* lds, const bf16_t* A, int lda, const bf16_t* Bt, int N, int K, int skipctx, const Epi& E) {
     const int BIDX = obid();
     pg8::Order S; S.init(N, (int)gridDim.x, BIDX, skipctx);
-    pg8::Gemm g{A, Bt, NR, N, K};
+    pg8::Gemm g{A, Bt, NR, N, K, lda};
     pg8::gemm_phase<Epi>(lds, g, S, E);
 }
 
-struct WDesc { const float* src; bf16_t* dst; int K, N, Nout, half; };
+struct WDesc { const float* src; bf16_t* dst; int K, N, Nout, half; const float* kscale; };
 DI void prep_weight(LAS float* tile, const WDesc w) {
     const int TIDX = otid(); const int BIDX = obid(); (void)TIDX; (void)BIDX;
     const int tid = TIDX;
@@ -314,6 +313,7 @@
             const int r = (tid >> 4) + rr * 32;
             f32x4 v = (f32x4){0.f, 0.f, 0.f, 0.f};
             if (scol + c4 < w.N) v = *(const f32x4*)(w.src + (size_t)(kt * 64 + r) * w.N + scol + c4);
+            if (w.kscale) v *= w.kscale[kt * 64 + r];
 #pragma unroll
             for (int i = 0; i < 4; ++i) tile[r * 65 + c4 + i] = v[i];
         }
@@ -403,35 +403,6 @@
     }
 }
 
-DI void mla_r1(const bf16_t* Z, bf16_t* CQN, bf16_t* CKVN, bf16_t* KR, const float* gq, const float* gkv) {
-    const int TIDX = otid(); const int BIDX = obid(); (void)TIDX; (void)BIDX;
-    const int wave = TIDX >> 6, lane = TIDX & 63;
-    for (int row = BIDX * 8 + wave; row < NR; row += gridDim.x * 8) {
-        const bf16_t* z = Z + (size_t)row * 768;
-        float q[6], kv[4];
-#pragma unroll
-        for (int i = 0; i < 3; ++i) { const unsigned u = *(const unsigned*)(z + lane * 6 + 2 * i); q[2 * i] = bf_lo(u); q[2 * i + 1] = bf_hi(u); }
-        { const u32x2 u = *(const u32x2*)(z + 384 + lane * 4); kv[0] = bf_lo(u[0]); kv[1] = bf_hi(u[0]); kv[2] = bf_lo(u[1]); kv[3] = bf_hi(u[1]); }
-        unsigned kr = 0;
-        if (lane < 16) kr = *(const unsigned*)(z + 640 + lane * 2);
-        float sq = 0.f, sk = 0.f;
-#pragma unroll
-        for (int i = 0; i < 6; ++i) sq += q[i] * q[i];
-#pragma unroll
-        for (int i = 0; i < 4; ++i) sk += kv[i] * kv[i];
-        sq = wsum(sq); sk = wsum(sk);
-        const float rq = rsqrtf(sq * (1.f / 384.f) + EPS), rk = rsqrtf(sk * (1.f / 256.f) + EPS);
-#pragma unroll
-        for (int i = 0; i < 3; ++i) {
-            const int c = lane * 6 + 2 * i;
-            *(unsigned*)(CQN + (size_t)row * 384 + c) = pk_bf16(q[2 * i] * rq * gq[c], q[2 * i + 1] * rq * gq[c + 1]);
-        }
-        { const int c = lane * 4;
-          *(u32x2*)(CKVN + (size_t)row * 256 + c) = (u32x2){pk_bf16(kv[0] * rk * gkv[c], kv[1] * rk * gkv[c + 1]), pk_bf16(kv[2] * rk * gkv[c + 2], kv[3] * rk * gkv[c + 3])}; }
-        if (lane < 16) *(unsigned*)(KR + (size_t)row * 32 + lane * 2) = kr;
-    }
-}
-
 DI void mla_rope8(float* v, int sub, int s) {
     const float pos = (float)((sub < 2) ? (s >> 6) : (s & 63));
     const bool isx2 = sub & 1;
@@ -444,21 +415,37 @@
     }
 }
 
-DI void mla_r2(bf16_t* QB, bf16_t* KV, const bf16_t* KR, const float* gqn, const float* gkn) {
+DI void mla_r2(bf16_t* QB, bf16_t* KV, const bf16_t* Z, const float* gqn, const float* gkn) {
     const int TIDX = otid(); const int BIDX = obid(); (void)TIDX; (void)BIDX;
     const int wave = TIDX >> 6, lane = TIDX & 63, hd = lane >> 2, sub = lane & 3;
     for (int row = BIDX * 8 + wave; row < NR; row += gridDim.x * 8) {
         const int b = row / TT, t = row - b * TT; const bool latent = t >= CTXL; const int s = t - CTXL;
+        const bf16_t* z = Z + (size_t)row * 768;
         bf16_t* qp = QB + (size_t)row * 1536 + hd * 96;
         bf16_t* kp = KV + (size_t)row * 2560 + hd * 160;
+        unsigned zq[3];
+#pragma unroll
+        for (int i = 0; i < 3; ++i) zq[i] = *(const unsigned*)(z + lane * 6 + 2 * i);
+        const u32x2 zk = *(const u32x2*)(z + 384 + lane * 4);
         const u32x4 q0 = *(const u32x4*)(qp + sub * 16), q1 = *(const u32x4*)(qp + sub * 16 + 8), q2 = *(const u32x4*)(qp + 64 + sub * 8);
         const u32x4 k0 = *(const u32x4*)(kp + sub * 16), k1 = *(const u32x4*)(kp + sub * 16 + 8);
         const u32x4 v0 = *(const u32x4*)(kp + 64 + sub * 16), v1 = *(const u32x4*)(kp + 64 + sub * 16 + 8);
-        const u32x4 k2 = *(const u32x4*)(KR + (size_t)row * 32 + sub * 8);
+        const u32x4 k2 = *(const u32x4*)(z + 640 + sub * 8);
         asm volatile("s_waitcnt vmcnt(0)" ::: "memory");
-        float qn[16], qr[8], kn[16], kr[8];
+        float sq0 = 0.f, sk0 = 0.f;
+#pragma unroll
+        for (int i = 0; i < 3; ++i) { const float a0 = bf_lo(zq[i]), a1 = bf_hi(zq[i]); sq0 += a0 * a0 + a1 * a1; }
+        { const float a0 = bf_lo(zk[0]), a1 = bf_hi(zk[0]), a2 = bf_lo(zk[1]), a3 = bf_hi(zk[1]); sk0 = a0 * a0 + a1 * a1 + a2 * a2 + a3 * a3; }
+        sq0 = wsum(sq0); sk0 = wsum(sk0);
+        const float rq0 = rsqrtf(sq0 * (1.f / 384.f) + EPS), rk0 = rsqrtf(sk0 * (1.f / 256.f) + EPS);
+        float qn[16], qr[8], kn[16], kr[8], vv[16];
         unpack8(q0, qn); unpack8(q1, qn + 8); unpack8(q2, qr);
         unpack8(k0, kn); unpack8(k1, kn + 8); unpack8(k2, kr);
+        unpack8(v0, vv); unpack8(v1, vv + 8);
+#pragma unroll
+        for (int i = 0; i < 16; ++i) { qn[i] *= rq0; kn[i] *= rk0; vv[i] *= rk0; }
+#pragma unroll
+        for (int i = 0; i < 8; ++i) qr[i] *= rq0;
         float sq = 0.f, sk = 0.f;
 #pragma unroll
         for (int i = 0; i < 16; ++i) { sq += qn[i] * qn[i]; sk += kn[i] * kn[i]; }
@@ -474,7 +461,7 @@
         if (latent) { mla_rope8(qr, sub, s); mla_rope8(kr, sub, s); }
         *(u32x4*)(qp + sub * 16) = pack8(qn); *(u32x4*)(qp + sub * 16 + 8) = pack8(qn + 8); *(u32x4*)(qp + 64 + sub * 8) = pack8(qr);
         *(u32x4*)(kp + sub * 16) = pack8(kn); *(u32x4*)(kp + sub * 16 + 8) = pack8(kn + 8); *(u32x4*)(kp + 64 + sub * 8) = pack8(kr);
-        *(u32x4*)(kp + 96 + sub * 16) = v0; *(u32x4*)(kp + 96 + sub * 16 + 8) = v1;
+        *(u32x4*)(kp + 96 + sub * 16) = pack8(vv); *(u32x4*)(kp + 96 + sub * 16 + 8) = pack8(vv + 8);
     }
 }
 
@@ -652,107 +639,172 @@
     }
 }
 
-DI void s5_scan_phase(LAS unsigned char* lds, const Params& p, const bf16_t* H, float* YF, float* YB) {
+DI void s5_scan_phase(LAS unsigned char* lds, const Params& p, bf16_t* H, float* YF) {
     const int TIDX = otid(); const int BIDX = obid(); (void)TIDX; (void)BIDX;
     const int wave = __builtin_amdgcn_readfirstlane(TIDX >> 6), lane = TIDX & 63;
     LAS float* BU = (LAS float*)(lds + wave * 12800);
     LAS bf16_t* Hh = (LAS bf16_t*)(lds + wave * 12800 + 8448);
     const int l15 = lane & 15, l4 = lane >> 4;
-    for (int item = BIDX * 8 + wave; item < NB * 2 * 64; item += gridDim.x * 8) {
-        const int g = item & 63, dir = (item >> 6) & 1, b = item >> 7;
-        const int pg = dir * 64 + g;
-        const float dt = __expf(p.in[I_SLDT][pg]);
-        const float* are = p.in[I_SARE] + pg * 64; const float* aim = p.in[I_SAIM] + pg * 64;
-        float abr, abi;
-        { const float ar = are[lane], ai = aim[lane]; const float mag = __expf(dt * ar); abr = mag * __cosf(dt * ai); abi = mag * __sinf(dt * ai); }
-        bf16x8 bfr[8], cfr[4];
-#pragma unroll
-        for (int nt = 0; nt < 8; ++nt) {
-            const int st = (nt & 3) * 16 + l15;
-            const float ar = are[st], ai = aim[st]; const float mag = __expf(dt * ar);
-            const float er = mag * __cosf(dt * ai), ei = mag * __sinf(dt * ai);
-            const float den = ar * ar + ai * ai, nr = er - 1.f;
-            const float fre = (nr * ar + ei * ai) / den, fim = (ei * ar - nr * ai) / den;
-            float bb[8];
-#pragma unroll
-            for (int j = 0; j < 8; ++j) bb[j] = 0.f;
-            if (lane < 32) {
-                const float* br = p.in[I_SBRE] + ((size_t)pg * 64 + st) * 16 + l4 * 8; const float* bi = p.in[I_SBIM] + ((size_t)pg * 64 + st) * 16 + l4 * 8;
-#pragma unroll
-                for (int j = 0; j < 8; ++j) bb[j] = (nt < 4) ? (fre * br[j] - fim * bi[j]) : (fre * bi[j] + fim * br[j]);
-            }
-            bfr[nt] = __builtin_bit_cast(bf16x8, pack8(bb));
-        }
-#pragma unroll
-        for (int kk = 0; kk < 4; ++kk) {
-            const int k = (kk & 1) * 32 + l4 * 8;
-            const float* cp = (kk < 2 ? p.in[I_SCRE] : p.in[I_SCIM]) + ((size_t)pg * 16 + l15) * 64 + k;
-            float cc[8];
-#pragma unroll
-            for (int j = 0; j < 8; ++j) cc[j] = (kk < 2) ? cp[j] : -cp[j];
-            cfr[kk] = __builtin_bit_cast(bf16x8, pack8(cc));
-        }
-        float* Y = dir ? YB : YF;
-        float hr = 0.f, hi = 0.f;
-        for (int j = 0; j < 144; ++j) {
-            const int tb = dir ? (j < 16 ? 16 * (15 - j) : 256 + 16 * (143 - j)) : 16 * j;
-            const size_t row0 = (size_t)b * TT + tb;
-            bf16x8 uf = (bf16x8){0, 0, 0, 0, 0, 0, 0, 0};
-            if (lane < 32) uf = *(const bf16x8*)(H + ((row0 + l15) << 10) + g * 16 + l4 * 8);
+    for (int item = BIDX * 8 + wave; item < NB * 64; item += gridDim.x * 8) {
+        const int g = item & 63, b = item >> 6;
+        const float dsk = p.in[I_SD][g * 16 + l15];
+        for (int dir = 0; dir < 2; ++dir) {
+            const int pg = dir * 64 + g;
+            const float dt = __expf(p.in[I_SLDT][pg]);
+            const float* are = p.in[I_SARE] + pg * 64; const float* aim = p.in[I_SAIM] + pg * 64;
+            float abr, abi;
+            { const float ar = are[lane], ai = aim[lane]; const float mag = __expf(dt * ar); abr = mag * __cosf(dt * ai); abi = mag * __sinf(dt * ai); }
+            bf16x8 bfr[8], cfr[4];
 #pragma unroll
             for (int nt = 0; nt < 8; ++nt) {
-                const f32x4 acc = __builtin_amdgcn_mfma_f32_16x16x32_bf16(uf, bfr[nt], (f32x4){0.f, 0.f, 0.f, 0.f}, 0, 0, 0);
-#pragma unroll
-                for (int i = 0; i < 4; ++i) BU[(l4 * 4 + i) * 132 + nt * 16 + l15] = acc[i];
-            }
-            float bur[16], bui[16];
-#pragma unroll
-            for (int tt = 0; tt < 16; ++tt) { bur[tt] = BU[tt * 132 + lane]; bui[tt] = BU[tt * 132 + 64 + lane]; }
-#pragma unroll
-            for (int tt = 0; tt < 16; ++tt) {
-                const int tok = dir ? 15 - tt : tt;
-                const float br_ = dir ? bur[15 - tt] : bur[tt], bi_ = dir ? bui[15 - tt] : bui[tt];
-                const float nhr = abr * hr - abi * hi + br_, nhi = abr * hi + abi * hr + bi_;
-                hr = nhr; hi = nhi;
-                const unsigned pr = pk_bf16(hr, hi);
-                Hh[tok * 136 + lane] = (bf16_t)(pr & 0xffffu); Hh[tok * 136 + 64 + lane] = (bf16_t)(pr >> 16);
-            }
-            f32x4 ya = (f32x4){0.f, 0.f, 0.f, 0.f};
+                const int st = (nt & 3) * 16 + l15;
+                const float ar = are[st], ai = aim[st]; const float mag = __expf(dt * ar);
+                const float er = mag * __cosf(dt * ai), ei = mag * __sinf(dt * ai);
+                const float den = ar * ar + ai * ai, nr = er - 1.f;
+                const float fre = (nr * ar + ei * ai) / den, fim = (ei * ar - nr * ai) / den;
+                float bb[8];
+#pragma unroll
+                for (int j = 0; j < 8; ++j) bb[j] = 0.f;
+                if (lane < 32) {
+                    const float* br = p.in[I_SBRE] + ((size_t)pg * 64 + st) * 16 + l4 * 8; const float* bi = p.in[I_SBIM] + ((size_t)pg * 64 + st) * 16 + l4 * 8;
+#pragma unroll
+                    for (int j = 0; j < 8; ++j) bb[j] = (nt < 4) ? (fre * br[j] - fim * bi[j]) : (fre * bi[j] + fim * br[j]);
+                }
+                bfr[nt] = __builtin_bit_cast(bf16x8, pack8(bb));
+            }
 #pragma unroll
             for (int kk = 0; kk < 4; ++kk) {
-                const bf16x8 af = *(const LAS bf16x8*)(Hh + l15 * 136 + kk * 32 + l4 * 8);
-                ya = __builtin_amdgcn_mfma_f32_16x16x32_bf16(af, cfr[kk], ya, 0, 0, 0);
-            }
-#pragma unroll
-            for (int i = 0; i < 4; ++i) Y[((row0 + l4 * 4 + i) << 10) + g * 16 + l15] = ya[i];
-        }
-    }
-}
-
-DI void s5_combine(bf16_t* H, const float* YF, const float* YB, const float* dsk) {
-    const int TIDX = otid(); const int BIDX = obid(); (void)TIDX; (void)BIDX;
-    const int wave = TIDX >> 6, lane = TIDX & 63;
-    for (int row = BIDX * 8 + wave; row < NR; row += gridDim.x * 8) {
-#pragma unroll
-        for (int hf = 0; hf < 2; ++hf) {
-            const int c0 = hf * 512 + lane * 8; const size_t o = ((size_t)row << 10) + c0;
-            float h[8]; unpack8(*(const u32x4*)(H + o), h);
-            float y[8];
-#pragma unroll
-            for (int q = 0; q < 2; ++q) {
-                const f32x4 f = *(const f32x4*)(YF + o + q * 4), bk = *(const f32x4*)(YB + o + q * 4), d = *(const f32x4*)(dsk + c0 + q * 4);
-#pragma unroll
-                for (int j = 0; j < 4; ++j) y[q * 4 + j] = gelu_tanh(d[j] * h[q * 4 + j] + f[j] + bk[j]);
-            }
-            *(u32x4*)(H + o) = pack8(y);
-        }
-    }
+                const int k = (kk & 1) * 32 + l4 * 8;
+                const float* cp = (kk < 2 ? p.in[I_SCRE] : p.in[I_SCIM]) + ((size_t)pg * 16 + l15) * 64 + k;
+                float cc[8];
+#pragma unroll
+                for (int j = 0; j < 8; ++j) cc[j] = (kk < 2) ? cp[j] : -cp[j];
+                cfr[kk] = __builtin_bit_cast(bf16x8, pack8(cc));
+            }
+            float hr = 0.f, hi = 0.f;
+            for (int j = 0; j < 144; ++j) {
+                const int tb = dir ? (j < 16 ? 16 * (15 - j) : 256 + 16 * (143 - j)) : 16 * j;
+                const size_t row0 = (size_t)b * TT + tb;
+                bf16x8 uf = (bf16x8){0, 0, 0, 0, 0, 0, 0, 0};
+                if (lane < 32) uf = *(const bf16x8*)(H + ((row0 + l15) << 10) + g * 16 + l4 * 8);
+#pragma unroll
+                for (int nt = 0; nt < 8; ++nt) {
+                    const f32x4 acc = __builtin_amdgcn_mfma_f32_16x16x32_bf16(uf, bfr[nt], (f32x4){0.f, 0.f, 0.f, 0.f}, 0, 0, 0);
+#pragma unroll
+                    for (int i = 0; i < 4; ++i) BU[(l4 * 4 + i) * 132 + nt * 16 + l15] = acc[i];
+                }
+                float bur[16], bui[16];
+#pragma unroll
+                for (int tt = 0; tt < 16; ++tt) { bur[tt] = BU[tt * 132 + lane]; bui[tt] = BU[tt * 132 + 64 + lane]; }
+                if (dir) {
+#pragma unroll
+                    for (int tt = 15; tt >= 0; --tt) {
+                        const float nhr = abr * hr - abi * hi + bur[tt], nhi = abr * hi + abi * hr + bui[tt];
+                        hr = nhr; hi = nhi;
+                        const unsigned pr = pk_bf16(hr, hi);
+                        Hh[tt * 136 + lane] = (bf16_t)(pr & 0xffffu); Hh[tt * 136 + 64 + lane] = (bf16_t)(pr >> 16);
+                    }
+                } else {
+#pragma unroll
+                    for (int tt = 0; tt < 16; ++tt) {
+                        const float nhr = abr * hr - abi * hi + bur[tt], nhi = abr * hi + abi * hr + bui[tt];
+                        hr = nhr; hi = nhi;
+                        const unsigned pr = pk_bf16(hr, hi);
+                        Hh[tt * 136 + lane] = (bf16_t)(pr & 0xffffu); Hh[tt * 136 + 64 + lane] = (bf16_t)(pr >> 16);
+                    }
+                }
+                f32x4 ya = (f32x4){0.f, 0.f, 0.f, 0.f};
+#pragma unroll
+                for (int kk = 0; kk < 4; ++kk) {
+                    const bf16x8 af = *(const LAS bf16x8*)(Hh + l15 * 136 + kk * 32 + l4 * 8);
+                    ya = __builtin_amdgcn_mfma_f32_16x16x32_bf16(af, cfr[kk], ya, 0, 0, 0);
+                }
+                if (dir == 0) {
+#pragma unroll
+                    for (int i = 0; i < 4; ++i) YF[((row0 + l4 * 4 + i) << 10) + g * 16 + l15] = ya[i];
+                } else {
+#pragma unroll
+                    for (int i = 0; i < 4; ++i) {
+                        const size_t o = ((row0 + l4 * 4 + i) << 10) + g * 16 + l15;
+                        const float u = __uint_as_float(((unsigned)H[o]) << 16);
+                        const float y = gelu_tanh(dsk * u + YF[o] + ya[i]);
+                        H[o] = (bf16_t)(pk_bf16(y, 0.f) & 0xffffu);
+                    }
+                }
+            }
+        }
+    }
+}
+
+#define XB_TMO      128
+#define XB_XCNT(j)  (256  + 64 * (j))
+#define XB_XSUB(j)  (1280 + 64 * (j))
+#define XB_XGEN(j)  (2304 + 64 * (j))
+#define XB_TOP      3328
+#define XB_TOPGEN   3392
+#define XCD_BAR_WORDS 3456
+#define XB_SPIN_CAP (1u << 18)
+DI unsigned xb_ld(unsigned* p)              { return __hip_atomic_load(p, __ATOMIC_RELAXED, __HIP_MEMORY_SCOPE_AGENT); }
+DI unsigned xb_add(unsigned* p, unsigned v) { return __hip_atomic_fetch_add(p, v, __ATOMIC_RELAXED, __HIP_MEMORY_SCOPE_AGENT); }
+DI unsigned xb_xcc_id() { return (unsigned)__builtin_amdgcn_s_getreg((3 << 11) | 20) & 0xFu; }
+#define XB_SPIN(cond, bar) do { unsigned _sp = 0; while (cond) { __builtin_amdgcn_s_sleep(1); \
+    if ((++_sp & 255u) == 0u) { if (xb_ld(&(bar)[XB_TMO])) break; if (_sp > XB_SPIN_CAP) { atomicAdd(&(bar)[XB_TMO], 1u); break; } } } } while (0)
+struct XcdBarrier { unsigned* bar; unsigned x; volatile LAS unsigned* st; };
+DI XcdBarrier xcd_barrier_post(unsigned* bar, volatile LAS unsigned* st) {
+    XcdBarrier b; b.bar = bar; b.x = xb_xcc_id(); b.st = st;
+    if (threadIdx.x == 0) (void)xb_add(&bar[XB_XCNT(b.x)], 1u);
+    return b;
+}
+DI void xcd_barrier_complete(unsigned* bar, unsigned x, unsigned& nloc, unsigned& nx) {
+    const unsigned G = gridDim.x * gridDim.y * gridDim.z;
+    unsigned sum, cnt, mine, sp = 0u;
+    for (;;) {
+        sum = 0u; cnt = 0u; mine = 0u;
+#pragma unroll
+        for (unsigned j = 0; j < 16; ++j) { const unsigned c = xb_ld(&bar[XB_XCNT(j)]); sum += c; cnt += (c > 0u) ? 1u : 0u; mine = (j == x) ? c : mine; }
+        if (sum == G) break;
+        __builtin_amdgcn_s_sleep(1);
+        if ((++sp & 255u) == 0u) { if (xb_ld(&bar[XB_TMO])) break; if (sp > XB_SPIN_CAP) { atomicAdd(&bar[XB_TMO], 1u); break; } }
+    }
+    nloc = mine > 0u ? mine : 1u; nx = cnt > 0u ? cnt : 1u;
+}
+DI void xcd_barrier(const XcdBarrier& b) {
+    asm volatile("s_waitcnt vmcnt(0)" ::: "memory");
+    __syncthreads();
+    if (threadIdx.x == 0) {
+        unsigned* bar = b.bar;
+        __builtin_amdgcn_s_waitcnt(0);
+        unsigned nloc = b.st[0], nx = b.st[1];
+        if (nloc == 0u) { xcd_barrier_complete(bar, b.x, nloc, nx); b.st[0] = nloc; b.st[1] = nx; }
+        const unsigned old = xb_add(&bar[XB_XSUB(b.x)], 1u);
+        const unsigned gen = old / nloc;
+        if (old + 1u == (gen + 1u) * nloc) {
+            __builtin_amdgcn_fence(__ATOMIC_RELEASE, "agent");
+            asm volatile("s_waitcnt vmcnt(0)" ::: "memory");
+            const unsigned og = xb_add(&bar[XB_TOP], 1u);
+            const unsigned tg = og / nx;
+            if (og + 1u == (tg + 1u) * nx) xb_add(&bar[XB_TOPGEN], 1u);
+            else XB_SPIN(xb_ld(&bar[XB_TOPGEN]) == tg, bar);
+            __builtin_amdgcn_fence(__ATOMIC_ACQUIRE, "agent");
+            xb_add(&bar[XB_XGEN(b.x)], 1u);
+            asm volatile("s_waitcnt vmcnt(0)" ::: "memory");
+        } else {
+            XB_SPIN(xb_ld(&bar[XB_XGEN(b.x)]) == gen, bar);
+            __builtin_amdgcn_fence(__ATOMIC_ACQUIRE, "agent");
+            asm volatile("s_waitcnt vmcnt(0)" ::: "memory");
+        }
+    }
+    __syncthreads();
 }
 
 __global__ void __launch_bounds__(512, 2) mega(const Params p) {
     extern __shared__ __attribute__((aligned(16))) unsigned char shm[];
     LAS unsigned char* lds = (LAS unsigned char*)shm;
     cg::grid_group grid = cg::this_grid();
+    LAS unsigned* xbst = (LAS unsigned*)(lds + 131072);
+    if (threadIdx.x < 4) xbst[threadIdx.x] = 0u;
+    __syncthreads();
+    const XcdBarrier xb = xcd_barrier_post((unsigned*)(p.ws + OFF_BAR), (volatile LAS unsigned*)xbst);
     unsigned char* ws = p.ws;
     float* ADA = (float*)(ws + OFF_ADA);
     float* XC = (float*)(ws + OFF_XC);
@@ -760,24 +812,24 @@
     float* LAT = p.out;
     int pid = 0;
 #define PH_BEGIN if (pid >= p.ph_lo && pid < p.ph_hi) {
-#define PH_END if (pid + 1 < p.ph_hi) grid.sync(); } ++pid;
+#define PH_END if (pid + 1 < p.ph_hi) { if (pid == 0) grid.sync(); else xcd_barrier(xb); } } ++pid;
 
     PH_BEGIN
     {
         LAS float* tile = (LAS float*)lds;
         for (int i = 0; i < 4; ++i) {
-            prep_weight(tile, WDesc{p.in[I_FWIN] + (size_t)i * 1024 * 5632, (bf16_t*)(ws + OFF_WFI + i * SZ_WFI), 1024, 5632, 5632, 2816});
-            prep_weight(tile, WDesc{p.in[I_FWOUT] + (size_t)i * 2816 * 1024, (bf16_t*)(ws + OFF_WFO + i * SZ_WFO), 2816, 1024, 1024, 0});
-        }
-        prep_weight(tile, WDesc{p.in[I_MWIN], (bf16_t*)(ws + OFF_WMI), 1024, 672, 768, 0});
-        prep_weight(tile, WDesc{p.in[I_MWUQ], (bf16_t*)(ws + OFF_WUQ), 384, 1536, 1536, 0});
-        prep_weight(tile, WDesc{p.in[I_MWUKV], (bf16_t*)(ws + OFF_WUKV), 256, 2048, 2048, 0});
-        prep_weight(tile, WDesc{p.in[I_MWO], (bf16_t*)(ws + OFF_WMO), 1024, 1024, 1024, 0});
-        prep_weight(tile, WDesc{p.in[I_SWGLU], (bf16_t*)(ws + OFF_WGLU), 1024, 2048, 2048, 1024});
-        prep_weight(tile, WDesc{p.in[I_NWQKV], (bf16_t*)(ws + OFF_WNQ), 1024, 3072, 3072, 0});
-        prep_weight(tile, WDesc{p.in[I_NWO], (bf16_t*)(ws + OFF_WNO), 1024, 1024, 1024, 0});
-        prep_weight(tile, WDesc{p.in[I_GWQKV], (bf16_t*)(ws + OFF_WGQ), 1024, 1536, 1536, 0});
-        prep_weight(tile, WDesc{p.in[I_GWO], (bf16_t*)(ws + OFF_WGO), 1024, 1024, 1024, 0});
+            prep_weight(tile, WDesc{p.in[I_FWIN] + (size_t)i * 1024 * 5632, (bf16_t*)(ws + OFF_WFI + i * SZ_WFI), 1024, 5632, 5632, 2816, nullptr});
+            prep_weight(tile, WDesc{p.in[I_FWOUT] + (size_t)i * 2816 * 1024, (bf16_t*)(ws + OFF_WFO + i * SZ_WFO), 2816, 1024, 1024, 0, nullptr});
+        }
+        prep_weight(tile, WDesc{p.in[I_MWIN], (bf16_t*)(ws + OFF_WMI), 1024, 672, 768, 0, nullptr});
+        prep_weight(tile, WDesc{p.in[I_MWUQ], (bf16_t*)(ws + OFF_WUQ), 384, 1536, 1536, 0, p.in[I_MGQ]});
+        prep_weight(tile, WDesc{p.in[I_MWUKV], (bf16_t*)(ws + OFF_WUKV), 256, 2048, 2048, 0, p.in[I_MGKV]});
+        prep_weight(tile, WDesc{p.in[I_MWO], (bf16_t*)(ws + OFF_WMO), 1024, 1024, 1024, 0, nullptr});
+        prep_weight(tile, WDesc{p.in[I_SWGLU], (bf16_t*)(ws + OFF_WGLU), 1024, 2048, 2048, 1024, nullptr});
+        prep_weight(tile, WDesc{p.in[I_NWQKV], (bf16_t*)(ws + OFF_WNQ), 1024, 3072, 3072, 0, nullptr});
+        prep_weight(tile, WDesc{p.in[I_NWO], (bf16_t*)(ws + OFF_WNO), 1024, 1024, 1024, 0, nullptr});
+        prep_weight(tile, WDesc{p.in[I_GWQKV], (bf16_t*)(ws + OFF_WGQ), 1024, 1536, 1536, 0, nullptr});
+        prep_weight(tile, WDesc{p.in[I_GWO], (bf16_t*)(ws + OFF_WGO), 1024, 1024, 1024, 0, nullptr});
         ada_phase(p, ADA);
     }
     PH_END
@@ -789,42 +841,35 @@
         norm_phase(layer == 0 ? p.in[I_X] : LAT, layer == 0 ? p.in[I_CTX] : XC, LAT, XC, layer == 0, p.in[I_NMIX] + layer * 1024, ada, 0, HB, false);
         PH_END
         if (layer == 0) {
-            bf16_t* Z = (bf16_t*)(ws + OFF_KV); bf16_t* KV = (bf16_t*)(ws + OFF_KV); bf16_t* QB = (bf16_t*)(ws + OFF_QB);
-            bf16_t* CQN = (bf16_t*)(ws + OFF_CQN); bf16_t* CKVN = (bf16_t*)(ws + OFF_CKVN); bf16_t* KR = (bf16_t*)(ws + OFF_KR);
-            PH_BEGIN
-            run_gemm(lds, HB, (const bf16_t*)(ws + OFF_WMI), 768, 1024, 0, pg8::EpiStore{Z, 768, 0});
-            PH_END
-            PH_BEGIN
-            mla_r1(Z, CQN, CKVN, KR, p.in[I_MGQ], p.in[I_MGKV]);
-            PH_END
-            PH_BEGIN
-            run_gemm(lds, CQN, (const bf16_t*)(ws + OFF_WUQ), 1536, 384, 0, pg8::EpiStore{QB, 1536, 0});
-            run_gemm(lds, CKVN, (const bf16_t*)(ws + OFF_WUKV), 2048, 256, 0, pg8::EpiStore{KV, 2560, 1});
-            PH_END
-            PH_BEGIN
-            mla_r2(QB, KV, KR, p.in[I_MGQN], p.in[I_MGKN]);
+            bf16_t* Z = (bf16_t*)(ws + OFF_Z); bf16_t* KV = (bf16_t*)(ws + OFF_KV); bf16_t* QB = (bf16_t*)(ws + OFF_QB);
+            PH_BEGIN
+            run_gemm(lds, HB, 1024, (const bf16_t*)(ws + OFF_WMI), 768, 1024, 0, pg8::EpiStore{Z, 768, 0});
+            PH_END
+            PH_BEGIN
+            run_gemm(lds, Z, 768, (const bf16_t*)(ws + OFF_WUQ), 1536, 384, 0, pg8::EpiStore{QB, 1536, 0});
+            run_gemm(lds, Z + 384, 768, (const bf16_t*)(ws + OFF_WUKV), 2048, 256, 0, pg8::EpiStore{KV, 2560, 1});
+            PH_END
+            PH_BEGIN
+            mla_r2(QB, KV, Z, p.in[I_MGQN], p.in[I_MGKN]);
             PH_END
             PH_BEGIN
             attn_phase<96, 64, 0>(lds, AttnArgs{QB, KV, KV + 96, HB, 1536, 96, 2560, 160, 2560, 160, 16, 0, 1, nullptr, 0.10206207261596575f * LOG2E});
             PH_END
             PH_BEGIN
-            run_gemm(lds, HB, (const bf16_t*)(ws + OFF_WMO), 1024, 1024, 0, pg8::EpiRes{LAT, XC, ada, 2});
+            run_gemm(lds, HB, 1024, (const bf16_t*)(ws + OFF_WMO), 1024, 1024, 0, pg8::EpiRes{LAT, XC, ada, 2});
             PH_END
         } else if (layer == 1) {
-            float* YF = (float*)(ws + OFF_BIG); float* YB = YF + (size_t)NR * 1024;
-            PH_BEGIN
-            s5_scan_phase(lds, p, HB, YF, YB);
-            PH_END
-            PH_BEGIN
-            s5_combine(HB, YF, YB, p.in[I_SD]);
-            PH_END
-            PH_BEGIN
-            run_gemm(lds, HB, (const bf16_t*)(ws + OFF_WGLU), 2048, 1024, 0, pg8::EpiGluRes{LAT, XC, ada, 2});
+            float* YF = (float*)(ws + OFF_BIG);
+            PH_BEGIN
+            s5_scan_phase(lds, p, HB, YF);
+            PH_END
+            PH_BEGIN
+            run_gemm(lds, HB, 1024, (const bf16_t*)(ws + OFF_WGLU), 2048, 1024, 0, pg8::EpiGluRes{LAT, XC, ada, 2});
             PH_END
         } else if (layer == 2) {
             bf16_t* QKV = (bf16_t*)(ws + OFF_BIG);
             PH_BEGIN
-            run_gemm(lds, HB, (const bf16_t*)(ws + OFF_WNQ), 3072, 1024, 0, pg8::EpiStore{QKV, 3072, 0});
+            run_gemm(lds, HB, 1024, (const bf16_t*)(ws + OFF_WNQ), 3072, 1024, 0, pg8::EpiStore{QKV, 3072, 0});
             PH_END
             PH_BEGIN
             headnorm_phase<64, 4, 0>(QKV, 3072, 16, 1024, 16, p.in[I_NGQN], p.in[I_NGKN]);
@@ -833,12 +878,12 @@
             attn_phase<64, 64, 1>(lds, AttnArgs{QKV, QKV + 1024, QKV + 2048, HB, 3072, 64, 3072, 64, 3072, 64, 16, 0, 1, p.in[I_NRPB], 0.125f * LOG2E});
             PH_END
             PH_BEGIN
-            run_gemm(lds, HB, (const bf16_t*)(ws + OFF_WNO), 1024, 1024, 0, pg8::EpiRes{LAT, XC, ada, 2});
+            run_gemm(lds, HB, 1024, (const bf16_t*)(ws + OFF_WNO), 1024, 1024, 0, pg8::EpiRes{LAT, XC, ada, 2});
             PH_END
         } else {
             bf16_t* QKV = (bf16_t*)(ws + OFF_BIG);
             PH_BEGIN
-            run_gemm(lds, HB, (const bf16_t*)(ws + OFF_WGQ), 1536, 1024, 0, pg8::EpiStore{QKV, 1536, 0});
+            run_gemm(lds, HB, 1024, (const bf16_t*)(ws + OFF_WGQ), 1536, 1024, 0, pg8::EpiStore{QKV, 1536, 0});
             PH_END
             PH_BEGIN
             headnorm_phase<128, 8, 1>(QKV, 1536, 8, 1024, 2, p.in[I_GGQN], p.in[I_GGKN]);
@@ -847,7 +892,7 @@
             attn_phase<128, 128, 0>(lds, AttnArgs{QKV, QKV + 1024, QKV + 1280, HB, 1536, 128, 1536, 128, 1536, 128, 8, 2, 0, nullptr, 0.08838834764831845f * LOG2E});
             PH_END
             PH_BEGIN
-            run_gemm(lds, HB, (const bf16_t*)(ws + OFF_WGO), 1024, 1024, 1, pg8::EpiRes{LAT, XC, ada, 2});
+            run_gemm(lds, HB, 1024, (const bf16_t*)(ws + OFF_WGO), 1024, 1024, 1, pg8::EpiRes{LAT, XC, ada, 2});
             PH_END
         }
         bf16_t* ACT = (bf16_t*)(ws + OFF_BIG);
@@ -855,10 +900,10 @@
         norm_phase(LAT, XC, LAT, XC, false, p.in[I_NFFN] + layer * 1024, ada, 3, HB, last);
         PH_END
         PH_BEGIN
-        run_gemm(lds, HB, (const bf16_t*)(ws + OFF_WFI + layer * SZ_WFI), 5632, 1024, last, pg8::EpiSwiglu{ACT, FH});
+        run_gemm(lds, HB, 1024, (const bf16_t*)(ws + OFF_WFI + layer * SZ_WFI), 5632, 1024, last, pg8::EpiSwiglu{ACT, FH});
         PH_END
         PH_BEGIN
-        run_gemm(lds, ACT, (const bf16_t*)(ws + OFF_WFO + layer * SZ_WFO), 1024, 2816, last, pg8::EpiRes{LAT, XC, ada, 5});
+        run_gemm(lds, ACT, 2816, (const bf16_t*)(ws + OFF_WFO + layer * SZ_WFO), 1024, 2816, last, pg8::EpiRes{LAT, XC, ada, 5});
         PH_END
     }
 }
@@ -878,6 +923,7 @@
     Params p; memset(&p, 0, sizeof(p));
     for (int i = 0; i < N_IN; ++i) p.in[i] = (const float*)d_in[i];
     p.out = (float*)d_out; p.ws = (unsigned char*)d_ws; p.ph_lo = 0; p.ph_hi = 1000;
+    hipMemsetAsync((unsigned char*)d_ws + OFF_BAR, 0, 16384, stream);
     void* args[] = {&p};
     hipError_t e = hipLaunchCooperativeKernel((const void*)mega, dim3(grid_blocks), dim3(512), args, LDS_BYTES, stream);
     if (e != hipSuccess) fprintf(stderr, "cooperative launch failed: %s (grid %d)\n", hipGetErrorString(e), grid_blocks);
```
